# Kernel optimization log

Hardware: AMD Instinct MI355X
Metric: run time of the kernel (lower is better)

Reference implementation:

```python
"""Hybrid bidirectional encoder trunk (4 post-norm DeepNorm layers), run on two request batches with the same weights.

Layer i uses token mixer (i mod 3): 0 = bidirectional RG-LRU (Griffin recurrent block), 1 = bidirectional Mamba-2 SSD,
2 = 2-D neighbourhood attention over a GRID_W-wide token grid. Every layer is followed by a squared-ReLU MLP.
Each sub-layer: x <- LayerNorm(ALPHA * x + f(x)).
Inputs : x_prompt (BATCH, SEQ, D_MODEL), x_sample (DEC_BATCH, DEC_SEQ, D_MODEL), weights stacked per mixer type.
Outputs: (y_prompt (BATCH, SEQ, D_MODEL), y_sample (DEC_BATCH, DEC_SEQ, D_MODEL)).
"""
import math
import jax, jax.numpy as jnp
from jax import lax
import numpy as np

D_MODEL = 2048
BATCH = 8
SEQ = 2048
DEPTH = 4
DEC_BATCH = 4
DEC_SEQ = 8192

N_MIXERS = 3
N_RG_LAYERS = (DEPTH + 2) // 3
N_SSD_LAYERS = (DEPTH + 1) // 3
N_NA_LAYERS = DEPTH // 3
ALPHA = (2 * DEPTH) ** 0.25
BETA = (8 * DEPTH) ** -0.25
LN_EPS = 1e-5
CONV_W = 4
CONV_PAD_L = 1
LRU_W = D_MODEL
LRU_BLOCKS = 8
LRU_BW = LRU_W // LRU_BLOCKS
LRU_C = 8.0
SSD_D_INNER = 2 * D_MODEL
SSD_HEAD_DIM = 64
SSD_HEADS = SSD_D_INNER // SSD_HEAD_DIM
SSD_GROUPS = 8
SSD_STATE = 128
SSD_CHUNK = 128
SSD_CONV_DIM = SSD_D_INNER + 2 * SSD_GROUPS * SSD_STATE
SSD_IN_DIM = SSD_D_INNER + SSD_CONV_DIM + 2 * SSD_HEADS
GRID_W = 64
WIN_H = 8
WIN_W = 16
NA_HEAD_DIM = 128
NA_HEADS = D_MODEL // NA_HEAD_DIM
NA_QBLK = WIN_W
NA_KBLK = 2 * WIN_W
NA_NBLK = GRID_W // NA_QBLK
MLP_HIDDEN = 4 * D_MODEL


def layer_norm(x, g, b):
    xf = x.astype(jnp.float32)
    mu = jnp.mean(xf, axis=-1, keepdims=True)
    xc = xf - mu
    var = jnp.mean(xc * xc, axis=-1, keepdims=True)
    return (xc * lax.rsqrt(var + LN_EPS) * g + b).astype(x.dtype)


def centred_dwconv(x, w, b):
    L = x.shape[1]
    xp = jnp.pad(x, ((0, 0), (CONV_PAD_L, CONV_W - 1 - CONV_PAD_L), (0, 0)))
    y = b
    for k in range(CONV_W):
        y = y + xp[:, k:k + L] * w[k]
    return y


def _lin_combine(left, right):
    a1, b1 = left
    a2, b2 = right
    return a1 * a2, a2 * b1 + b2


def linear_scan(a, b, reverse):
    if reverse:
        a, b = jnp.flip(a, axis=1), jnp.flip(b, axis=1)
    _, h = lax.associative_scan(_lin_combine, (a, b), axis=1)
    return jnp.flip(h, axis=1) if reverse else h


def rglru_mixer(x, w_in, conv_w, conv_b, w_a, b_a, w_x, b_x, lam, w_out):
    bsz, L, _ = x.shape
    gate, u = jnp.split(x @ w_in, 2, axis=-1)
    gate = jax.nn.gelu(gate)
    u = centred_dwconv(u, conv_w, conv_b)
    ub = u.reshape(bsz, L, LRU_BLOCKS, LRU_BW)
    h = jnp.zeros((bsz, L, LRU_W), jnp.float32)
    for d in range(2):
        r = jax.nn.sigmoid(jnp.einsum('blnk,nkj->blnj', ub, w_a[d]).reshape(bsz, L, LRU_W) + b_a[d])
        i = jax.nn.sigmoid(jnp.einsum('blnk,nkj->blnj', ub, w_x[d]).reshape(bsz, L, LRU_W) + b_x[d])
        log_a = -LRU_C * r.astype(jnp.float32) * jax.nn.softplus(-lam[d].astype(jnp.float32))
        a = jnp.exp(log_a)
        inp = jnp.sqrt(-jnp.expm1(2.0 * log_a)) * (i * u).astype(jnp.float32)
        h = h + linear_scan(a, inp, reverse=(d == 1))
    y = (h * gate.astype(jnp.float32)).astype(x.dtype)
    return y @ w_out


def ssd_chunked(xs, dt, A, B, C):
    """Forward SSD: h_t = exp(dt_t A) h_{t-1} + dt_t x_t B_t^T, y_t = h_t C_t.
    xs (b,L,H,P), dt (b,L,H), A (H,), B/C (b,L,G,N) -> (b,L,H,P) float32."""
    bsz, L, H, P = xs.shape
    G, N = B.shape[-2:]
    Hg = H // G
    nc = L // SSD_CHUNK
    f32 = jnp.float32
    x = xs.astype(f32).reshape(bsz, nc, SSD_CHUNK, G, Hg, P)
    dt = dt.astype(f32).reshape(bsz, nc, SSD_CHUNK, G, Hg)
    B = B.astype(f32).reshape(bsz, nc, SSD_CHUNK, G, N)
    C = C.astype(f32).reshape(bsz, nc, SSD_CHUNK, G, N)
    xdt = x * dt[..., None]
    a_cum = jnp.cumsum(dt * A.astype(f32).reshape(G, Hg), axis=2)
    causal = jnp.tril(jnp.ones((SSD_CHUNK, SSD_CHUNK), dtype=bool))
    seg = a_cum[:, :, :, None] - a_cum[:, :, None, :]
    decay = jnp.exp(jnp.where(causal[:, :, None, None], seg, -jnp.inf))
    cb = jnp.einsum('bclgn,bcsgn->bclsg', C, B)
    y_diag = jnp.einsum('bclsgh,bcsghp->bclghp', cb[..., None] * decay, xdt)
    decay_end = jnp.exp(a_cum[:, :, -1:] - a_cum)
    states = jnp.einsum('bclgn,bclghp->bcghpn', B, xdt * decay_end[..., None])
    chunk_decay = jnp.exp(a_cum[:, :, -1])

    def carry_step(h, inp):
        st, dec = inp
        return h * dec[..., None, None] + st, h

    h0 = jnp.zeros((bsz, G, Hg, P, N), f32)
    _, h_in = lax.scan(carry_step, h0, (jnp.moveaxis(states, 1, 0), jnp.moveaxis(chunk_decay, 1, 0)))
    h_in = jnp.moveaxis(h_in, 0, 1)
    y_off = jnp.einsum('bclgn,bcghpn->bclghp', C, h_in) * jnp.exp(a_cum)[..., None]
    return (y_diag + y_off).reshape(bsz, L, H, P)


def ssd_mixer(x, w_in, conv_w, conv_b, dt_bias, a_log, d_skip, norm_g, w_out):
    bsz, L, _ = x.shape
    f32 = jnp.float32
    proj = x @ w_in
    z, xbc, dt = jnp.split(proj, [SSD_D_INNER, SSD_D_INNER + SSD_CONV_DIM], axis=-1)
    xbc = jax.nn.silu(centred_dwconv(xbc, conv_w, conv_b))
    xs, Bm, Cm = jnp.split(xbc, [SSD_D_INNER, SSD_D_INNER + SSD_GROUPS * SSD_STATE], axis=-1)
    xs = xs.reshape(bsz, L, SSD_HEADS, SSD_HEAD_DIM)
    Bm = Bm.reshape(bsz, L, SSD_GROUPS, SSD_STATE)
    Cm = Cm.reshape(bsz, L, SSD_GROUPS, SSD_STATE)
    dt = jax.nn.softplus(dt.astype(f32).reshape(bsz, L, 2, SSD_HEADS) + dt_bias.astype(f32))
    A = -jnp.exp(a_log.astype(f32))
    flip = lambda t: jnp.flip(t, axis=1)
    y_f = ssd_chunked(xs, dt[:, :, 0], A[0], Bm, Cm)
    y_b = flip(ssd_chunked(flip(xs), flip(dt[:, :, 1]), A[1], flip(Bm), flip(Cm)))
    y = y_f + y_b + xs.astype(f32) * d_skip.astype(f32)[:, None]
    y = y.reshape(bsz, L, SSD_D_INNER) * jax.nn.silu(z.astype(f32))
    yg = y.reshape(bsz, L, SSD_GROUPS, SSD_D_INNER // SSD_GROUPS)
    yg = yg * lax.rsqrt(jnp.mean(yg * yg, axis=-1, keepdims=True) + LN_EPS)
    y = (yg.reshape(bsz, L, SSD_D_INNER) * norm_g).astype(x.dtype)
    return y @ w_out


def natten_mixer(x, w_qkv, b_qkv, rpb, w_out):
    bsz, L, _ = x.shape
    rows = L // GRID_W
    kh = min(WIN_H, rows)
    qkv = (x @ w_qkv + b_qkv).reshape(bsz, rows, GRID_W, 3, NA_HEADS, NA_HEAD_DIM)
    q = qkv[:, :, :, 0] * (NA_HEAD_DIM ** -0.5)
    k = qkv[:, :, :, 1]
    v = qkv[:, :, :, 2]
    qcol = np.arange(GRID_W).reshape(NA_NBLK, NA_QBLK)
    kstart = np.clip(np.arange(NA_NBLK) * NA_QBLK - WIN_W // 2, 0, GRID_W - NA_KBLK)
    kcol = kstart[:, None] + np.arange(NA_KBLK)
    wstart = np.clip(qcol - WIN_W // 2, 0, GRID_W - WIN_W)
    col_ok = (kcol[:, None, :] >= wstart[..., None]) & (kcol[:, None, :] < wstart[..., None] + WIN_W)
    dx_idx = np.clip(kcol[:, None, :] - qcol[:, :, None] + WIN_W - 1, 0, 2 * WIN_W - 2)
    col_bias = jnp.transpose(rpb[:, :, dx_idx], (0, 2, 3, 1, 4)).astype(jnp.float32)
    kc = k[:, :, kcol]
    vc = v[:, :, kcol]
    q = q.reshape(bsz, rows, NA_NBLK, NA_QBLK, NA_HEADS, NA_HEAD_DIM)

    def row_block(r):
        rs = jnp.clip(r - kh // 2, 0, rows - kh)
        kr = lax.dynamic_slice_in_dim(kc, rs, kh, axis=1)
        vr = lax.dynamic_slice_in_dim(vc, rs, kh, axis=1)
        qr = lax.dynamic_index_in_dim(q, r, axis=1, keepdims=False)
        s = jnp.einsum('bjqhd,bkjchd->bhjqkc', qr, kr).astype(jnp.float32)
        dy_idx = rs + jnp.arange(kh) - r + (WIN_H - 1)
        s = s + jnp.take(col_bias, dy_idx, axis=3)[None]
        s = jnp.where(col_ok[:, :, None, :], s, -jnp.inf)
        p = jax.nn.softmax(s.reshape(bsz, NA_HEADS, NA_NBLK, NA_QBLK, kh * NA_KBLK), axis=-1)
        p = p.reshape(s.shape).astype(vr.dtype)
        return jnp.einsum('bhjqkc,bkjchd->bjqhd', p, vr)

    o = lax.map(row_block, jnp.arange(rows))
    o = jnp.moveaxis(o, 0, 1).reshape(bsz, L, D_MODEL)
    return o @ w_out


def sq_relu_mlp(x, w_up, w_down):
    return jnp.square(jax.nn.relu(x @ w_up)) @ w_down


def setup_inputs(seed: int = 0) -> dict:
    key = jax.random.key(seed)
    ks = iter(jax.random.split(key, 32))
    f32 = jnp.float32

    def nrm(shape, fan_in, scale=1.0):
        return jax.random.normal(next(ks), shape, f32) * (scale * fan_in ** -0.5)

    def small(shape, s=0.01):
        return jax.random.normal(next(ks), shape, f32) * s

    x_prompt = jax.random.normal(next(ks), (BATCH, SEQ, D_MODEL), f32)
    x_sample = jax.random.normal(next(ks), (DEC_BATCH, DEC_SEQ, D_MODEL), f32)
    nR, nS, nN = N_RG_LAYERS, N_SSD_LAYERS, N_NA_LAYERS
    rg_w_in = nrm((nR, D_MODEL, 2 * LRU_W), D_MODEL)
    rg_conv_w = nrm((nR, CONV_W, LRU_W), CONV_W)
    rg_conv_b = small((nR, LRU_W))
    rg_w_a = nrm((nR, 2, LRU_BLOCKS, LRU_BW, LRU_BW), LRU_BW)
    rg_b_a = small((nR, 2, LRU_W))
    rg_w_x = nrm((nR, 2, LRU_BLOCKS, LRU_BW, LRU_BW), LRU_BW)
    rg_b_x = small((nR, 2, LRU_W))
    a0 = jax.random.uniform(next(ks), (nR, 2, LRU_W), f32, minval=0.9, maxval=0.999)
    s0 = a0 ** (1.0 / LRU_C)
    rg_lambda = jnp.log(s0) - jnp.log1p(-s0)
    rg_w_out = nrm((nR, LRU_W, D_MODEL), LRU_W, BETA)
    ssd_w_in = nrm((nS, D_MODEL, SSD_IN_DIM), D_MODEL)
    ssd_conv_w = nrm((nS, CONV_W, SSD_CONV_DIM), CONV_W)
    ssd_conv_b = small((nS, SSD_CONV_DIM))
    dt0 = jnp.exp(jax.random.uniform(next(ks), (nS, 2, SSD_HEADS), f32, minval=math.log(1e-3), maxval=math.log(1e-1)))
    ssd_dt_bias = dt0 + jnp.log(-jnp.expm1(-dt0))
    ssd_a_log = jnp.log(jax.random.uniform(next(ks), (nS, 2, SSD_HEADS), f32, minval=1.0, maxval=16.0))
    ssd_d = 1.0 + small((nS, SSD_HEADS))
    ssd_norm_g = 1.0 + small((nS, SSD_D_INNER))
    ssd_w_out = nrm((nS, SSD_D_INNER, D_MODEL), SSD_D_INNER, BETA)
    na_w_qkv = nrm((nN, D_MODEL, 3 * D_MODEL), D_MODEL)
    na_b_qkv = small((nN, 3 * D_MODEL))
    na_rpb = small((nN, NA_HEADS, 2 * WIN_H - 1, 2 * WIN_W - 1), 0.02)
    na_w_out = nrm((nN, D_MODEL, D_MODEL), D_MODEL, BETA)
    mlp_w_up = nrm((DEPTH, D_MODEL, MLP_HIDDEN), D_MODEL)
    mlp_w_down = nrm((DEPTH, MLP_HIDDEN, D_MODEL), MLP_HIDDEN, BETA)
    ln1_g = 1.0 + small((DEPTH, D_MODEL))
    ln1_b = small((DEPTH, D_MODEL))
    ln2_g = 1.0 + small((DEPTH, D_MODEL))
    ln2_b = small((DEPTH, D_MODEL))
    return {"x_prompt": x_prompt, "x_sample": x_sample,
            "rg_w_in": rg_w_in, "rg_conv_w": rg_conv_w, "rg_conv_b": rg_conv_b,
            "rg_w_a": rg_w_a, "rg_b_a": rg_b_a, "rg_w_x": rg_w_x, "rg_b_x": rg_b_x,
            "rg_lambda": rg_lambda, "rg_w_out": rg_w_out,
            "ssd_w_in": ssd_w_in, "ssd_conv_w": ssd_conv_w, "ssd_conv_b": ssd_conv_b,
            "ssd_dt_bias": ssd_dt_bias, "ssd_a_log": ssd_a_log, "ssd_d": ssd_d,
            "ssd_norm_g": ssd_norm_g, "ssd_w_out": ssd_w_out,
            "na_w_qkv": na_w_qkv, "na_b_qkv": na_b_qkv, "na_rpb": na_rpb, "na_w_out": na_w_out,
            "mlp_w_up": mlp_w_up, "mlp_w_down": mlp_w_down,
            "ln1_g": ln1_g, "ln1_b": ln1_b, "ln2_g": ln2_g, "ln2_b": ln2_b}


def reference(x_prompt, x_sample,
              rg_w_in, rg_conv_w, rg_conv_b, rg_w_a, rg_b_a, rg_w_x, rg_b_x, rg_lambda, rg_w_out,
              ssd_w_in, ssd_conv_w, ssd_conv_b, ssd_dt_bias, ssd_a_log, ssd_d, ssd_norm_g, ssd_w_out,
              na_w_qkv, na_b_qkv, na_rpb, na_w_out,
              mlp_w_up, mlp_w_down,
              ln1_g, ln1_b, ln2_g, ln2_b):
    def trunk(x):
        for i in range(DEPTH):
            kind = i % N_MIXERS
            j = i // N_MIXERS
            if kind == 0:
                h = rglru_mixer(x, rg_w_in[j], rg_conv_w[j], rg_conv_b[j], rg_w_a[j], rg_b_a[j],
                                rg_w_x[j], rg_b_x[j], rg_lambda[j], rg_w_out[j])
            elif kind == 1:
                h = ssd_mixer(x, ssd_w_in[j], ssd_conv_w[j], ssd_conv_b[j], ssd_dt_bias[j],
                              ssd_a_log[j], ssd_d[j], ssd_norm_g[j], ssd_w_out[j])
            else:
                h = natten_mixer(x, na_w_qkv[j], na_b_qkv[j], na_rpb[j], na_w_out[j])
            x = layer_norm(ALPHA * x + h, ln1_g[i], ln1_b[i])
            x = layer_norm(ALPHA * x + sq_relu_mlp(x, mlp_w_up[i], mlp_w_down[i]), ln2_g[i], ln2_b[i])
        return x

    y_prompt = trunk(x_prompt)
    y_sample = trunk(x_sample)
    return (y_prompt, y_sample)
```

## Files before the change

### kernel.hip

```cpp
#include <hip/hip_runtime.h>
#include <cstdio>
#include <cstdint>

#ifndef MK_N_LAUNCHES
#define MK_N_LAUNCHES 1
#endif
#ifndef MK_CHECK
#define MK_CHECK 0
#endif

#define LAS __attribute__((address_space(3)))
#define GAS __attribute__((address_space(1)))
typedef unsigned short bf16;
typedef short bf16x8 __attribute__((ext_vector_type(8)));
typedef short s16x4 __attribute__((ext_vector_type(4)));
typedef float f32x2 __attribute__((ext_vector_type(2)));
typedef float f32x4 __attribute__((ext_vector_type(4)));
typedef float f32x16 __attribute__((ext_vector_type(16)));
typedef unsigned u32x2 __attribute__((ext_vector_type(2)));
typedef unsigned u32x4 __attribute__((ext_vector_type(4)));
typedef __bf16 bf16x2_t __attribute__((ext_vector_type(2)));
typedef short v4i16_t __attribute__((ext_vector_type(4)));
typedef GAS unsigned gu32;

constexpr int D = 2048, TG = 8192, NGROUP = 6, DEPTH = 4, NWAVES = 8, NTHR = 512;
constexpr int HID = 8192;
constexpr int SSD_DI = 4096, SSD_NH = 64, SSD_NG = 8, SSD_NS = 128, SSD_CH = 128, SSD_XBC = 6144, SSD_NIN = 10368, SSD_NIN_PAD = 10496;
constexpr int NA_H = 16, NA_HD = 128;
constexpr float ALPHA = 1.681792830507429f, LN_EPS = 1e-5f;

constexpr size_t MiB = 1u << 20;
constexpr size_t WS_CTL = 0, CTL_ZERO_BYTES = 256 * 1024;
constexpr size_t WS_W = 1 * MiB;
constexpr size_t W_RGIN = 0;
constexpr size_t W_RGGATE = W_RGIN + 2ull * 4096 * 2048;
constexpr size_t W_RGOUT = W_RGGATE + 2ull * 32 * 256 * 256;
constexpr size_t W_SSDIN = W_RGOUT + 2ull * 2048 * 2048;
constexpr size_t W_SSDOUT = W_SSDIN + (size_t)SSD_NIN_PAD * 2048;
constexpr size_t W_NAQKV = W_SSDOUT + 2048ull * 4096;
constexpr size_t W_NAOUT = W_NAQKV + 6144ull * 2048;
constexpr size_t W_UP = W_NAOUT + 2048ull * 2048;
constexpr size_t W_DOWN = W_UP + 4ull * 8192 * 2048;
constexpr size_t W_END = W_DOWN + 4ull * 8192 * 2048;
constexpr size_t WS_SCR = ((WS_W + W_END * 2 + MiB - 1) / MiB) * MiB;
constexpr size_t S_XB = 0;
constexpr size_t S_YB = 32 * MiB;
constexpr size_t S_MIX = 96 * MiB;
constexpr size_t S_HID = S_MIX;
constexpr size_t S_RG_GATE = S_MIX, S_RG_URAW = S_MIX + 32 * MiB, S_RG_U = S_MIX + 64 * MiB, S_RG_LA = S_MIX + 96 * MiB  , S_RG_INP = S_MIX + 160 * MiB  ;
constexpr size_t S_RG_HEND = S_MIX + 224 * MiB, S_RG_PROD = S_MIX + 226 * MiB, S_RG_HIN = S_MIX + 228 * MiB;
constexpr size_t S_SSD_ZS = S_MIX, S_SSD_XBCR = S_MIX + 64 * MiB, S_SSD_XT = S_MIX + 160 * MiB, S_SSD_BM = S_MIX + 224 * MiB, S_SSD_CM = S_MIX + 240 * MiB;
constexpr size_t S_SSD_DT = S_MIX + 256 * MiB, S_SSD_DEC = S_MIX + 260 * MiB, S_SSD_ST = S_MIX + 261 * MiB;
constexpr size_t S_NA_Q = S_MIX, S_NA_K = S_MIX + 32 * MiB, S_NA_V = S_MIX + 64 * MiB;
constexpr size_t S_END = S_MIX + 389 * MiB;
constexpr size_t WS_NEED = WS_SCR + S_END;

constexpr int CW_BAR = 4096;
constexpr int CW_CHK = 1024;
constexpr size_t WS_SPT = 512 * 1024;

constexpr int RING_BYTES = 131072;
constexpr int LDSCTL_OFF = RING_BYTES, MISC_OFF = LDSCTL_OFF + 320;
constexpr int LDS_BYTES = 147456;

#define RLX_AGENT __ATOMIC_RELAXED, __HIP_MEMORY_SCOPE_AGENT
#define LDS_WAIT() asm volatile("s_waitcnt lgkmcnt(0)" ::: "memory")
#define VM_WAIT() asm volatile("s_waitcnt vmcnt(0)" ::: "memory")
__device__ __forceinline__ unsigned pk2(float lo, float hi) { f32x2 v = {lo, hi}; bf16x2_t b = __builtin_convertvector(v, bf16x2_t); return __builtin_bit_cast(unsigned, b); }
__device__ __forceinline__ float bflo(unsigned w) { return __uint_as_float(w << 16); }
__device__ __forceinline__ float bfhi(unsigned w) { return __uint_as_float(w & 0xffff0000u); }
__device__ __forceinline__ float bf2f(bf16 b) { return __uint_as_float(((unsigned)b) << 16); }
__device__ __forceinline__ float frcp_(float x) { return __builtin_amdgcn_rcpf(x); }
__device__ __forceinline__ float fsqrt_(float x) { return __builtin_amdgcn_sqrtf(x); }
__device__ __forceinline__ float sigmoidf_(float x) { return frcp_(1.0f + __expf(-x)); }
__device__ __forceinline__ float siluf_(float x) { return x * frcp_(1.0f + __expf(-x)); }
__device__ __forceinline__ float gelu_tanh_(float v) { const float u = 1.5957691216057308f * (v + 0.044715f * v * v * v); return v * frcp_(1.0f + __expf(-u)); }
__device__ __forceinline__ float softplusf_(float v) { return v > 20.f ? v : log1pf(__expf(v)); }
__device__ __forceinline__ float shfl_lane(float v, int srclane) { return __int_as_float(__builtin_amdgcn_ds_bpermute(srclane << 2, __float_as_int(v))); }
__device__ __forceinline__ float wave_sum(float v, int lane) {
#pragma unroll
    for (int o = 1; o < 64; o <<= 1) v += shfl_lane(v, lane ^ o);
    return v;
}

#define XB_TMO      128
#define XB_XCNT(j)  (256  + 64 * (j))
#define XB_XSUB(j)  (1280 + 64 * (j))
#define XB_XGEN(j)  (2304 + 64 * (j))
#define XB_TOP      3328
#define XB_TOPGEN   3392
#define XCD_BAR_WORDS 3456
#define XB_SPIN_CAP (1u << 22)

__device__ __forceinline__ unsigned xb_ld(unsigned* p)              { return __hip_atomic_load(p, __ATOMIC_RELAXED, __HIP_MEMORY_SCOPE_AGENT); }
__device__ __forceinline__ unsigned xb_add(unsigned* p, unsigned v) { return __hip_atomic_fetch_add(p, v, __ATOMIC_RELAXED, __HIP_MEMORY_SCOPE_AGENT); }
__device__ __forceinline__ unsigned xb_xcc_id() { return (unsigned)__builtin_amdgcn_s_getreg((3 << 11) | 20) & 0xFu; }
#define XB_SPIN(cond, bar) do { unsigned _sp = 0; while (cond) { __builtin_amdgcn_s_sleep(1); \
    if ((++_sp & 255u) == 0u) { if (xb_ld(&(bar)[XB_TMO])) break; if (_sp > XB_SPIN_CAP) { atomicAdd(&(bar)[XB_TMO], 1u); break; } } } } while (0)

struct XcdBarrier { unsigned* bar; unsigned x; volatile LAS unsigned* st; };

__device__ __forceinline__ XcdBarrier xcd_barrier_post(unsigned* bar, volatile LAS unsigned* st) {
    XcdBarrier b; b.bar = bar; b.x = xb_xcc_id(); b.st = st;
    if (threadIdx.x == 0) (void)xb_add(&bar[XB_XCNT(b.x)], 1u);
    return b;
}
__device__ __forceinline__ void xcd_barrier_complete(unsigned* bar, unsigned x, unsigned& nloc, unsigned& nx) {
    const unsigned G = gridDim.x * gridDim.y * gridDim.z;
    unsigned sum, cnt, mine, sp = 0u;
    for (;;) {
        sum = 0u; cnt = 0u; mine = 0u;
#pragma unroll
        for (unsigned j = 0; j < 16; ++j) { const unsigned c = xb_ld(&bar[XB_XCNT(j)]); sum += c; cnt += (c > 0u) ? 1u : 0u; mine = (j == x) ? c : mine; }
        if (sum == G) break;
        __builtin_amdgcn_s_sleep(1);
        if ((++sp & 255u) == 0u) { if (xb_ld(&bar[XB_TMO])) break; if (sp > XB_SPIN_CAP) { atomicAdd(&bar[XB_TMO], 1u); break; } }
    }
    nloc = mine > 0u ? mine : 1u; nx = cnt > 0u ? cnt : 1u;
}
__device__ __forceinline__ void xcd_barrier(const XcdBarrier& b) {
    asm volatile("s_waitcnt vmcnt(0)" ::: "memory");
    __syncthreads();
    if (threadIdx.x == 0) {
        unsigned* bar = b.bar;
        __builtin_amdgcn_s_waitcnt(0);
        unsigned nloc = b.st[0], nx = b.st[1];
        if (nloc == 0u) { xcd_barrier_complete(bar, b.x, nloc, nx); b.st[0] = nloc; b.st[1] = nx; }
        const unsigned old = xb_add(&bar[XB_XSUB(b.x)], 1u);
        const unsigned gen = old / nloc;
        if (old + 1u == (gen + 1u) * nloc) {
            __builtin_amdgcn_fence(__ATOMIC_RELEASE, "agent");
            asm volatile("s_waitcnt vmcnt(0)" ::: "memory");
            const unsigned og = xb_add(&bar[XB_TOP], 1u);
            const unsigned tg = og / nx;
            if (og + 1u == (tg + 1u) * nx) xb_add(&bar[XB_TOPGEN], 1u);
            else XB_SPIN(xb_ld(&bar[XB_TOPGEN]) == tg, bar);
            __builtin_amdgcn_fence(__ATOMIC_ACQUIRE, "agent");
            xb_add(&bar[XB_XGEN(b.x)], 1u);
            asm volatile("s_waitcnt vmcnt(0)" ::: "memory");
        } else {
            XB_SPIN(xb_ld(&bar[XB_XGEN(b.x)]) == gen, bar);
            __builtin_amdgcn_fence(__ATOMIC_ACQUIRE, "agent");
            asm volatile("s_waitcnt vmcnt(0)" ::: "memory");
        }
    }
    __syncthreads();
}

namespace pg8 {
constexpr int BM = 256, BK = 64, HALF = 128, HTB = HALF * BK * 2, STAGE_BYTES = 8 * HTB, NXCD = 8, WGM = 8;
__host__ __device__ __forceinline__ int lds_byte(int r, int c) { const int st = (r >> 4) * 2 + (c >> 5), rr = r & 15, cc = c & 31, ob = rr * 64 + cc * 2; return st * 1024 + (ob ^ (((ob >> 9) & 1) << 5)); }
__host__ __device__ __forceinline__ void stage_rc(int b, int& R, int& C) { const int st = b / 1024, sb = b % 1024, swz = sb ^ (((sb >> 9) & 1) << 5); R = (st >> 1) * 16 + swz / 64; C = (st & 1) * 32 + (swz % 64) / 2; }
__host__ __device__ __forceinline__ int perm32(int rho) { const int n = rho >> 4, i = rho & 15; return 8 * (i >> 2) + 4 * n + (i & 3); }

struct Unit { int pm, pn; };
struct Gemm { const bf16* A; const bf16* Bt; int lda, ldb, K, mode; };
__device__ __forceinline__ const char* a_base(const Gemm& g, const Unit& u) { return (const char*)(g.A + (size_t)u.pm * BM * g.lda + (g.mode == 1 ? ((u.pn >> 1) & 7) * 256 : 0)); }
__device__ __forceinline__ const char* b_base(const Gemm& g, const Unit& u) { return (const char*)(g.Bt + (size_t)u.pn * BM * g.ldb); }

struct StaticOrder {
    int nM, nN, nwg, G, c;
    __host__ __device__ void init(int M, int N, int G_, int c_) { nM = M / BM; nN = N / BM; nwg = nM * nN; G = G_; c = c_; }
    __host__ __device__ bool next(int i, Unit& u) const {
        const long L = (long)i * G + c; if (L >= nwg) return false;
        int wgid = (int)L; { const int q = nwg / NXCD, r = nwg % NXCD, xcd = wgid % NXCD, off = wgid / NXCD; wgid = (xcd < r ? xcd * (q + 1) : r * (q + 1) + (xcd - r) * q) + off; }
        const int nig = WGM * nN, gid = wgid / nig, fm = gid * WGM, gsz = (nM - fm) < WGM ? (nM - fm) : WGM;
        u.pm = fm + ((wgid % nig) % gsz); u.pn = (wgid % nig) / gsz; return true;
    }
};

template <class Epi, bool ALIGN_EPI = true, bool SP2 = true>
__device__ __forceinline__ void gemm_phase(LAS unsigned char* lds, const Gemm g, const StaticOrder& S, const Epi& E) {
    int tid_o = threadIdx.x; asm volatile("" : "+v"(tid_o));
    const int tid = tid_o, wid = __builtin_amdgcn_readfirstlane(tid >> 6), lane = tid & 63, wr = wid >> 2, wc = wid & 3, fr = lane & 15, fq = lane >> 4;
    const int K = g.K, nt = K / BK;
    unsigned voffA[2], voffB[2];
#pragma unroll
    for (int i = 0; i < 2; ++i) { int R, C; stage_rc(tid * 16 + i * 8192, R, C); const int Rb = Epi::PERM ? ((R & ~31) + perm32(R & 31)) : R;
        voffA[i] = (unsigned)(R * g.lda + C) * 2u; voffB[i] = (unsigned)(Rb * g.ldb + C) * 2u; }
    const size_t kstep = (size_t)(BK * 2);
    const size_t hstepA = (size_t)HALF * g.lda * 2, hstepB = (size_t)HALF * g.ldb * 2;
    const unsigned ldsw = (unsigned)wid * 1024u;
    const int aoff = lds_byte(wr * 64 + fr, fq * 8), boff = lds_byte(wc * 32 + fr, fq * 8);
#define PG8_SA(b, h) (((b) * 2 + (h)) * HTB)
#define PG8_SB(b, h) ((4 + (b) * 2 + (h)) * HTB)
#define PG8_STAGE(bufoff, gbase, voff) do { _Pragma("unroll") for (int _i = 0; _i < 2; ++_i) \
        __builtin_amdgcn_global_load_lds((const unsigned*)((const char*)(gbase) + (voff)[_i]), (LAS unsigned*)(lds + (bufoff) + ldsw + _i * 8192), 16, 0, 0); } while (0)
#define PG8_LDA(dst, b, h) do { _Pragma("unroll") for (int m = 0; m < 4; ++m) _Pragma("unroll") for (int k = 0; k < 2; ++k) dst[m][k] = *(const LAS bf16x8*)(lds + PG8_SA(b, h) + aoff + m * 2048 + k * 1024); } while (0)
#define PG8_LDB(dst, b, h) do { _Pragma("unroll") for (int n = 0; n < 2; ++n) _Pragma("unroll") for (int k = 0; k < 2; ++k) dst[n][k] = *(const LAS bf16x8*)(lds + PG8_SB(b, h) + boff + n * 2048 + k * 1024); } while (0)
#define PG8_MMA(ai, bj, At, Bt) do { __builtin_amdgcn_s_setprio(1); _Pragma("unroll") for (int m = 0; m < 4; ++m) _Pragma("unroll") for (int n = 0; n < 2; ++n) _Pragma("unroll") for (int k = 0; k < 2; ++k) \
        acc[ai][bj][m][n] = __builtin_amdgcn_mfma_f32_16x16x32_bf16(Bt[n][k], At[m][k], acc[ai][bj][m][n], 0, 0, 0); __builtin_amdgcn_s_setprio(0); } while (0)
#define PG8_WAIT_V(n) asm volatile("s_waitcnt vmcnt(" #n ")" ::: "memory")
#define PG8_WAIT_L(n) asm volatile("s_waitcnt lgkmcnt(" #n ")" ::: "memory")
#define PG8_BAR __builtin_amdgcn_s_barrier()
#define PG8_SCHED __builtin_amdgcn_sched_barrier(0)
    Unit cur, nxt; int ui = 0;
    if (!S.next(0, cur)) return;
    f32x4 acc[2][2][4][2];
#pragma unroll
    for (int a = 0; a < 2; ++a)
#pragma unroll
        for (int b = 0; b < 2; ++b)
#pragma unroll
            for (int m = 0; m < 4; ++m)
#pragma unroll
                for (int n = 0; n < 2; ++n) acc[a][b][m][n] = (f32x4){0.f, 0.f, 0.f, 0.f};
    bf16x8 At[4][2], B0[2][2], B1[2][2];
    const char* cA = a_base(g, cur); const char* cB = b_base(g, cur);
    if constexpr (SP2) {
        PG8_STAGE(PG8_SB(0, 0), cB, voffB); PG8_STAGE(PG8_SB(0, 1), cB + hstepB, voffB); PG8_STAGE(PG8_SA(0, 0), cA, voffA); PG8_STAGE(PG8_SA(0, 1), cA + hstepA, voffA);
        if (wr == 1) PG8_BAR;
        PG8_WAIT_V(2); PG8_BAR;
        PG8_STAGE(PG8_SB(1, 0), cB + kstep, voffB); PG8_STAGE(PG8_SA(1, 0), cA + kstep, voffA); PG8_STAGE(PG8_SB(1, 1), cB + hstepB + kstep, voffB);
        PG8_WAIT_V(6); PG8_BAR;
    } else {
        PG8_STAGE(PG8_SB(0, 0), cB, voffB); PG8_STAGE(PG8_SA(0, 0), cA, voffA); PG8_STAGE(PG8_SB(0, 1), cB + hstepB, voffB); PG8_STAGE(PG8_SA(0, 1), cA + hstepA, voffA);
        if (wr == 1) PG8_BAR;
        PG8_WAIT_V(4); PG8_BAR;
        PG8_STAGE(PG8_SB(1, 0), cB + kstep, voffB); PG8_STAGE(PG8_SA(1, 0), cA + kstep, voffA); PG8_STAGE(PG8_SB(1, 1), cB + hstepB + kstep, voffB);
        PG8_WAIT_V(6); PG8_BAR;
    }
    for (;;) {
        const bool has_next = S.next(ui + 1, nxt);
        const char* nA = has_next ? a_base(g, nxt) : cA; const char* nB = has_next ? b_base(g, nxt) : cB;
#pragma unroll 1
        for (int t = 0; t < nt; t += 2) {
            const bool last = (t == nt - 2);
            const char* a1 = cA + (size_t)(t + 1) * kstep;
            const char* a2 = last ? nA : cA + (size_t)(t + 2) * kstep; const char* b2 = last ? nB : cB + (size_t)(t + 2) * kstep;
            const char* a3 = a2 + kstep; const char* b3 = b2 + kstep;
            if constexpr (SP2) {
            PG8_LDB(B0, 0, 0); PG8_LDB(B1, 0, 1); PG8_SCHED; PG8_LDA(At, 0, 0); PG8_STAGE(PG8_SA(1, 1), a1 + hstepA, voffA);
            PG8_WAIT_V(8); PG8_WAIT_L(0); PG8_BAR; PG8_MMA(0, 0, At, B0); PG8_MMA(0, 1, At, B1); PG8_BAR; PG8_SCHED;
            PG8_LDA(At, 0, 1); PG8_STAGE(PG8_SB(0, 0), b2, voffB); PG8_STAGE(PG8_SB(0, 1), b2 + hstepB, voffB); PG8_STAGE(PG8_SA(0, 0), a2, voffA);
            PG8_WAIT_V(8); PG8_WAIT_L(0); PG8_BAR; PG8_MMA(1, 0, At, B0); PG8_MMA(1, 1, At, B1); PG8_BAR; PG8_SCHED;
            PG8_LDB(B0, 1, 0); PG8_LDB(B1, 1, 1); PG8_SCHED; PG8_LDA(At, 1, 0); PG8_STAGE(PG8_SA(0, 1), a2 + hstepA, voffA);
            PG8_WAIT_V(8); PG8_WAIT_L(0); PG8_BAR; PG8_MMA(0, 0, At, B0); PG8_MMA(0, 1, At, B1); PG8_BAR; PG8_SCHED;
            PG8_LDA(At, 1, 1); PG8_STAGE(PG8_SB(1, 0), b3, voffB); PG8_STAGE(PG8_SB(1, 1), b3 + hstepB, voffB); PG8_STAGE(PG8_SA(1, 0), a3, voffA);
            PG8_WAIT_V(8); PG8_WAIT_L(0); PG8_BAR; PG8_MMA(1, 0, At, B0); PG8_MMA(1, 1, At, B1); PG8_BAR; PG8_SCHED;
            } else {
            PG8_LDB(B0, 0, 0); PG8_SCHED; PG8_LDA(At, 0, 0); PG8_STAGE(PG8_SA(1, 1), a1 + hstepA, voffA);
            PG8_WAIT_L(8); PG8_BAR; PG8_WAIT_L(0); PG8_MMA(0, 0, At, B0); PG8_BAR; PG8_SCHED;
            PG8_LDB(B1, 0, 1); PG8_STAGE(PG8_SB(0, 0), b2, voffB);
            PG8_BAR; PG8_WAIT_L(0); PG8_MMA(0, 1, At, B1); PG8_BAR;
            PG8_LDA(At, 0, 1); PG8_STAGE(PG8_SA(0, 0), a2, voffA);
            PG8_BAR; PG8_WAIT_L(0); PG8_MMA(1, 0, At, B0); PG8_BAR; PG8_SCHED;
            PG8_STAGE(PG8_SB(0, 1), b2 + hstepB, voffB);
            PG8_WAIT_V(6); PG8_BAR; PG8_MMA(1, 1, At, B1); PG8_BAR;
            PG8_LDB(B0, 1, 0); PG8_SCHED; PG8_LDA(At, 1, 0); PG8_STAGE(PG8_SA(0, 1), a2 + hstepA, voffA);
            PG8_WAIT_L(8); PG8_BAR; PG8_WAIT_L(0); PG8_MMA(0, 0, At, B0); PG8_BAR; PG8_SCHED;
            PG8_LDB(B1, 1, 1); PG8_STAGE(PG8_SB(1, 0), b3, voffB);
            PG8_BAR; PG8_WAIT_L(0); PG8_MMA(0, 1, At, B1); PG8_BAR;
            PG8_LDA(At, 1, 1); PG8_STAGE(PG8_SA(1, 0), a3, voffA);
            PG8_BAR; PG8_WAIT_L(0); PG8_MMA(1, 0, At, B0); PG8_BAR; PG8_SCHED;
            PG8_STAGE(PG8_SB(1, 1), b3 + hstepB, voffB);
            PG8_WAIT_V(6); PG8_BAR; PG8_MMA(1, 1, At, B1); PG8_BAR;
            }
        }
        if constexpr (ALIGN_EPI) { if (wr == 0) PG8_BAR; }
        E(acc, cur, wr, wc, fr, fq);
        if (!has_next) break;
#pragma unroll
        for (int a = 0; a < 2; ++a)
#pragma unroll
            for (int b = 0; b < 2; ++b)
#pragma unroll
                for (int m = 0; m < 4; ++m)
#pragma unroll
                    for (int n = 0; n < 2; ++n) acc[a][b][m][n] = (f32x4){0.f, 0.f, 0.f, 0.f};
        cur = nxt; cA = nA; cB = nB; ++ui;
        if constexpr (ALIGN_EPI) { if (wr == 1) PG8_BAR; }
    }
    PG8_WAIT_V(0);
    if constexpr (!ALIGN_EPI) { if (wr == 0) PG8_BAR; }
    PG8_BAR;
#undef PG8_SA
#undef PG8_SB
#undef PG8_STAGE
#undef PG8_LDA
#undef PG8_LDB
#undef PG8_MMA
#undef PG8_WAIT_V
#undef PG8_WAIT_L
#undef PG8_BAR
#undef PG8_SCHED
}

typedef f32x4 AccT[2][2][4][2];
struct EpiResid {
    static constexpr bool PERM = false;
    float* X; int ldc; float alpha;
    __device__ __forceinline__ void operator()(const AccT& acc, const Unit& u, int wr, int wc, int fr_in, int fq_in) const {
        int fr = fr_in, fq = fq_in; asm volatile("" : "+v"(fr), "+v"(fq));
        const int row0 = u.pm * BM + wr * 64 + fr, col0 = u.pn * BM + wc * 32 + 4 * fq;
#pragma unroll
        for (int ai = 0; ai < 2; ++ai)
#pragma unroll
            for (int m = 0; m < 4; ++m) { float* rowp = X + (size_t)(row0 + ai * HALF + m * 16) * ldc + col0;
                f32x4 xv[2][2];
#pragma unroll
                for (int bj = 0; bj < 2; ++bj)
#pragma unroll
                    for (int n = 0; n < 2; ++n) xv[bj][n] = *(const f32x4*)(rowp + bj * HALF + n * 16);
#pragma unroll
                for (int bj = 0; bj < 2; ++bj)
#pragma unroll
                    for (int n = 0; n < 2; ++n) *(f32x4*)(rowp + bj * HALF + n * 16) = xv[bj][n] * alpha + acc[ai][bj][m][n]; }
    }
};
struct EpiRelu2 {
    static constexpr bool PERM = true;
    bf16* O; int ldc;
    __device__ __forceinline__ void operator()(const AccT& acc, const Unit& u, int wr, int wc, int fr_in, int fq_in) const {
        int fr = fr_in, fq = fq_in; asm volatile("" : "+v"(fr), "+v"(fq));
        const int row0 = u.pm * BM + wr * 64 + fr, col0 = u.pn * BM + wc * 32 + 8 * fq;
#pragma unroll
        for (int ai = 0; ai < 2; ++ai)
#pragma unroll
            for (int m = 0; m < 4; ++m) { bf16* rowp = O + (size_t)(row0 + ai * HALF + m * 16) * ldc + col0;
#pragma unroll
                for (int bj = 0; bj < 2; ++bj) { f32x4 v0 = acc[ai][bj][m][0], v1 = acc[ai][bj][m][1];
#pragma unroll
                    for (int j = 0; j < 4; ++j) { const float a = fmaxf(v0[j], 0.f), b = fmaxf(v1[j], 0.f); v0[j] = a * a; v1[j] = b * b; }
                    u32x4 w; w.x = pk2(v0[0], v0[1]); w.y = pk2(v0[2], v0[3]); w.z = pk2(v1[0], v1[1]); w.w = pk2(v1[2], v1[3]);
                    *(u32x4*)(rowp + bj * HALF) = w; } }
    }
};
struct EpiRgIn {
    static constexpr bool PERM = true;
    bf16* GATE; bf16* URAW;
    __device__ __forceinline__ void operator()(const AccT& acc, const Unit& u, int wr, int wc, int fr_in, int fq_in) const {
        int fr = fr_in, fq = fq_in; asm volatile("" : "+v"(fr), "+v"(fq));
        const bool isg = u.pn < 8; bf16* base = isg ? GATE : URAW;
        const int row0 = u.pm * BM + wr * 64 + fr, col0 = (u.pn & 7) * BM + wc * 32 + 8 * fq;
#pragma unroll
        for (int ai = 0; ai < 2; ++ai)
#pragma unroll
            for (int m = 0; m < 4; ++m) { bf16* rowp = base + (size_t)(row0 + ai * HALF + m * 16) * D + col0;
#pragma unroll
                for (int bj = 0; bj < 2; ++bj) { f32x4 v0 = acc[ai][bj][m][0], v1 = acc[ai][bj][m][1];
                    if (isg) {
#pragma unroll
                        for (int j = 0; j < 4; ++j) { v0[j] = gelu_tanh_(v0[j]); v1[j] = gelu_tanh_(v1[j]); } }
                    u32x4 w; w.x = pk2(v0[0], v0[1]); w.y = pk2(v0[2], v0[3]); w.z = pk2(v1[0], v1[1]); w.w = pk2(v1[2], v1[3]);
                    *(u32x4*)(rowp + bj * HALF) = w; } }
    }
};
struct EpiRgGates {
    static constexpr bool PERM = true;
    const bf16* U; bf16* LA; bf16* INP; const float* ba; const float* bx; const float* spt;
    __device__ __forceinline__ void operator()(const AccT& acc, const Unit& u, int wr, int wc, int fr_in, int fq_in) const {
        int fr = fr_in, fq = fq_in; asm volatile("" : "+v"(fr), "+v"(fq));
        const int d = u.pn >> 4, nb = (u.pn >> 1) & 7, half = u.pn & 1;
        const int c0 = nb * 256 + half * 128 + wc * 32 + 8 * fq;
        const int row0 = u.pm * BM + wr * 64 + fr;
        bf16* la = LA + (size_t)d * TG * D; bf16* inp = INP + (size_t)d * TG * D;
#pragma unroll
        for (int n = 0; n < 2; ++n) {
            const f32x4 pba = *(const f32x4*)(ba + d * D + c0 + 4 * n), pbx = *(const f32x4*)(bx + d * D + c0 + 4 * n), psp = *(const f32x4*)(spt + d * D + c0 + 4 * n);
#pragma unroll
            for (int ai = 0; ai < 2; ++ai)
#pragma unroll
                for (int m = 0; m < 4; ++m) { const size_t off = (size_t)(row0 + ai * HALF + m * 16) * D + c0 + 4 * n;
                    const u32x2 uw = *(const u32x2*)(U + off);
                    const float uv[4] = {bflo(uw.x), bfhi(uw.x), bflo(uw.y), bfhi(uw.y)};
                    float lv[4], iv[4];
#pragma unroll
                    for (int j = 0; j < 4; ++j) { const float r = sigmoidf_(acc[ai][0][m][n][j] + pba[j]); const float ig = sigmoidf_(acc[ai][1][m][n][j] + pbx[j]);
                        const float l = r * psp[j]; const float a2 = __expf(2.0f * l); lv[j] = l; iv[j] = fsqrt_(fmaxf(1.0f - a2, 0.f)) * ig * uv[j]; }
                    u32x2 w; w.x = pk2(lv[0], lv[1]); w.y = pk2(lv[2], lv[3]); *(u32x2*)(la + off) = w;
                    u32x2 v; v.x = pk2(iv[0], iv[1]); v.y = pk2(iv[2], iv[3]); *(u32x2*)(inp + off) = v; }
            asm volatile("" ::: "memory");
        }
    }
};
struct EpiSsdIn {
    static constexpr bool PERM = true;
    bf16* ZS; bf16* XBCR; float* DT; const float* dtb;
    __device__ __forceinline__ void operator()(const AccT& acc, const Unit& u, int wr, int wc, int fr_in, int fq_in) const {
        int fr = fr_in, fq = fq_in; asm volatile("" : "+v"(fr), "+v"(fq));
        const int row0 = u.pm * BM + wr * 64 + fr, cw = wc * 32 + 8 * fq;
        if (u.pn < 40) {
            const bool isz = u.pn < 16; bf16* base = isz ? ZS + (size_t)u.pn * BM : XBCR + (size_t)(u.pn - 16) * BM; const int ldc = isz ? SSD_DI : SSD_XBC;
#pragma unroll
            for (int ai = 0; ai < 2; ++ai)
#pragma unroll
                for (int m = 0; m < 4; ++m) { bf16* rowp = base + (size_t)(row0 + ai * HALF + m * 16) * ldc + cw;
#pragma unroll
                    for (int bj = 0; bj < 2; ++bj) { f32x4 v0 = acc[ai][bj][m][0], v1 = acc[ai][bj][m][1];
                        if (isz) {
#pragma unroll
                            for (int j = 0; j < 4; ++j) { v0[j] = siluf_(v0[j]); v1[j] = siluf_(v1[j]); } }
                        u32x4 w; w.x = pk2(v0[0], v0[1]); w.y = pk2(v0[2], v0[3]); w.z = pk2(v1[0], v1[1]); w.w = pk2(v1[2], v1[3]);
                        *(u32x4*)(rowp + bj * HALF) = w; } }
        } else {
            f32x4 b0 = *(const f32x4*)(dtb + cw), b1 = *(const f32x4*)(dtb + cw + 4);
#pragma unroll
            for (int ai = 0; ai < 2; ++ai)
#pragma unroll
                for (int m = 0; m < 4; ++m) { float* rowp = DT + (size_t)(row0 + ai * HALF + m * 16) * 128 + cw;
                    f32x4 v0 = acc[ai][0][m][0] + b0, v1 = acc[ai][0][m][1] + b1;
#pragma unroll
                    for (int j = 0; j < 4; ++j) { v0[j] = softplusf_(v0[j]); v1[j] = softplusf_(v1[j]); }
                    *(f32x4*)(rowp) = v0; *(f32x4*)(rowp + 4) = v1; }
        }
    }
};
struct EpiQkv {
    static constexpr bool PERM = true;
    bf16* Q; const float* bias;
    __device__ __forceinline__ void operator()(const AccT& acc, const Unit& u, int wr, int wc, int fr_in, int fq_in) const {
        int fr = fr_in, fq = fq_in; asm volatile("" : "+v"(fr), "+v"(fq));
        const int t = u.pn >> 3; bf16* base = Q + (size_t)t * TG * D; const float sc = t == 0 ? 0.08838834764831845f : 1.0f;
        const int row0 = u.pm * BM + wr * 64 + fr, col0 = (u.pn & 7) * BM + wc * 32 + 8 * fq, bcol0 = u.pn * BM + wc * 32 + 8 * fq;
#pragma unroll
        for (int bj = 0; bj < 2; ++bj) {
            const f32x4 bv0 = *(const f32x4*)(bias + bcol0 + bj * HALF), bv1 = *(const f32x4*)(bias + bcol0 + bj * HALF + 4);
#pragma unroll
            for (int ai = 0; ai < 2; ++ai)
#pragma unroll
                for (int m = 0; m < 4; ++m) { bf16* rowp = base + (size_t)(row0 + ai * HALF + m * 16) * D + col0;
                    const f32x4 v0 = (acc[ai][bj][m][0] + bv0) * sc, v1 = (acc[ai][bj][m][1] + bv1) * sc;
                    u32x4 w; w.x = pk2(v0[0], v0[1]); w.y = pk2(v0[2], v0[3]); w.z = pk2(v1[0], v1[1]); w.w = pk2(v1[2], v1[3]);
                    *(u32x4*)(rowp + bj * HALF) = w; }
            asm volatile("" ::: "memory");
        }
    }
};
}

struct Frame {
    LAS unsigned char* lds;
    int tid, lane, wave, G, gw, ngw;
};

__device__ __forceinline__ Frame phase_frame(const Frame& F0) {
    Frame F = F0; int t = threadIdx.x; asm volatile("" : "+v"(t));
    F.tid = t; F.lane = t & 63; F.wave = __builtin_amdgcn_readfirstlane(t >> 6); F.gw = blockIdx.x * NWAVES + F.wave; return F;
}
__device__ __forceinline__ void transpose_item(const float* W, int ldw, bf16* WT, int ldt, int k0, int n0, int drow0, LAS float* scr, int lane) {
#pragma unroll 8
    for (int i = 0; i < 32; ++i) { const int kk = 2 * i + (lane >> 5); scr[kk * 33 + (lane & 31)] = W[(size_t)(k0 + kk) * ldw + n0 + (lane & 31)]; }
    LDS_WAIT(); asm volatile("" ::: "memory");
    const int c = lane & 7;
#pragma unroll
    for (int j = 0; j < 4; ++j) { const int n = (lane >> 3) + 8 * j; const LAS float* s = scr + (8 * c) * 33 + n;
        u32x4 o; o.x = pk2(s[0 * 33], s[1 * 33]); o.y = pk2(s[2 * 33], s[3 * 33]); o.z = pk2(s[4 * 33], s[5 * 33]); o.w = pk2(s[6 * 33], s[7 * 33]);
        *(GAS u32x4*)(WT + (size_t)(drow0 + n) * ldt + k0 + 8 * c) = o; }
    LDS_WAIT(); asm volatile("" ::: "memory");
}
__device__ __forceinline__ void conv_matrix(const Frame& F, const float* W, int K, int N, bf16* WT, LAS float* scr) {
    const int nblk = N / 32, nitems = (K / 64) * nblk;
    for (int it = F.gw; it < nitems; it += F.ngw) { const int kb = it / nblk, nb = it % nblk; transpose_item(W, N, WT, K, 64 * kb, 32 * nb, 32 * nb, scr, F.lane); }
}
__device__ __forceinline__ void p_prologue(const Frame& F0, const float* const* in, bf16* Wb, float* spt) {
    const Frame F = phase_frame(F0);
    LAS float* scr = (LAS float*)(F.lds + F.wave * 16384);
    for (int l = 0; l < 2; ++l) {
        conv_matrix(F, in[2] + (size_t)l * 2048 * 4096, 2048, 4096, Wb + W_RGIN + (size_t)l * 4096 * 2048, scr);
        conv_matrix(F, in[10] + (size_t)l * 2048 * 2048, 2048, 2048, Wb + W_RGOUT + (size_t)l * 2048 * 2048, scr);
    }
    for (int it = F.gw; it < 2 * 2 * 16 * 32; it += F.ngw) {
        const int sub = it & 31, mat = it >> 5;
        const int dn = mat & 15, ax = (mat >> 4) & 1, l = mat >> 5;
        const int kb = sub >> 3, nb = sub & 7, j0 = 32 * nb;
        const float* W = in[ax ? 7 : 5] + ((size_t)(l * 16 + dn)) * 65536;
        bf16* WT = Wb + W_RGGATE + (size_t)l * 32 * 65536 + (size_t)(dn * 2 + (j0 >> 7)) * 65536;
        transpose_item(W, 256, WT, 256, 64 * kb, j0, (j0 & 127) + 128 * ax, scr, F.lane);
    }
    for (int i = F.gw * 64 + F.lane; i < 2 * 2 * 2048; i += F.ngw * 64) spt[i] = -8.0f * softplusf_(-in[9][i]);
    conv_matrix(F, in[11], 2048, SSD_NIN, Wb + W_SSDIN, scr);
    { u32x4* z = (u32x4*)(Wb + W_SSDIN + (size_t)SSD_NIN * 2048); const int n16 = (SSD_NIN_PAD - SSD_NIN) * 2048 / 8;
      for (int i = F.gw * 64 + F.lane; i < n16; i += F.ngw * 64) z[i] = (u32x4){0u, 0u, 0u, 0u}; }
    conv_matrix(F, in[18], 4096, 2048, Wb + W_SSDOUT, scr);
    conv_matrix(F, in[19], 2048, 6144, Wb + W_NAQKV, scr);
    conv_matrix(F, in[22], 2048, 2048, Wb + W_NAOUT, scr);
    for (int l = 0; l < 4; ++l) {
        conv_matrix(F, in[23] + (size_t)l * 2048 * 8192, 2048, 8192, Wb + W_UP + (size_t)l * 8192 * 2048, scr);
        conv_matrix(F, in[24] + (size_t)l * 8192 * 2048, 8192, 2048, Wb + W_DOWN + (size_t)l * 2048 * 8192, scr);
    }
}

__device__ __forceinline__ void p_copy(const Frame& F0, const float* src, float* X, bf16* XB) {
    const Frame F = phase_frame(F0);
    const int n4 = TG * D / 4;
    for (int i = F.gw * 64 + F.lane; i < n4; i += F.ngw * 64) { const f32x4 v = ((const f32x4*)src)[i]; ((f32x4*)X)[i] = v; u32x2 w; w.x = pk2(v.x, v.y); w.y = pk2(v.z, v.w); ((u32x2*)XB)[i] = w; }
}
__device__ __forceinline__ void p_ln(const Frame& F0, float* X, bf16* XB, const float* g, const float* b) {
    const Frame F = phase_frame(F0);
    for (int m = F.gw; m < TG; m += F.ngw) {
        f32x4* xr = (f32x4*)(X + (size_t)m * D) + F.lane;
        f32x4 v[8]; float s = 0.f;
#pragma unroll
        for (int j = 0; j < 8; ++j) { v[j] = xr[64 * j]; s += (v[j].x + v[j].y) + (v[j].z + v[j].w); }
        const float mean = wave_sum(s, F.lane) * (1.f / D); float s2 = 0.f;
#pragma unroll
        for (int j = 0; j < 8; ++j) { v[j] = v[j] - mean; s2 += (v[j].x * v[j].x + v[j].y * v[j].y) + (v[j].z * v[j].z + v[j].w * v[j].w); }
        const float rstd = rsqrtf(wave_sum(s2, F.lane) * (1.f / D) + LN_EPS);
        u32x2* o8 = (u32x2*)(XB + (size_t)m * D) + F.lane;
#pragma unroll
        for (int j = 0; j < 8; ++j) { const f32x4 gg = ((const f32x4*)g)[F.lane + 64 * j], bb = ((const f32x4*)b)[F.lane + 64 * j];
            const f32x4 y = v[j] * rstd * gg + bb; xr[64 * j] = y; u32x2 w; w.x = pk2(y.x, y.y); w.y = pk2(y.z, y.w); o8[64 * j] = w; }
    }
}

template <int MODE>
__device__ __forceinline__ void p_conv(const Frame& F0, const bf16* in, int C, int L, const float* cw, const float* cb, bf16* out0, bf16* out1, bf16* out2) {
    const Frame F = phase_frame(F0);
    const int ncb = C / 512, nitems = (TG / 16) * ncb;
    for (int it = F.gw; it < nitems; it += F.ngw) {
        const int cbk = it % ncb, run = it / ncb, t0 = run * 16, c0 = cbk * 512 + F.lane * 8;
        const int tl = t0 % L;
        float w[4][8], bias[8];
#pragma unroll
        for (int k = 0; k < 4; ++k) { const f32x4 a = *(const f32x4*)(cw + (size_t)k * C + c0), b = *(const f32x4*)(cw + (size_t)k * C + c0 + 4);
            w[k][0] = a.x; w[k][1] = a.y; w[k][2] = a.z; w[k][3] = a.w; w[k][4] = b.x; w[k][5] = b.y; w[k][6] = b.z; w[k][7] = b.w; }
        { const f32x4 a = *(const f32x4*)(cb + c0), b = *(const f32x4*)(cb + c0 + 4); bias[0] = a.x; bias[1] = a.y; bias[2] = a.z; bias[3] = a.w; bias[4] = b.x; bias[5] = b.y; bias[6] = b.z; bias[7] = b.w; }
        u32x4 rows[19];
#pragma unroll
        for (int i = 0; i < 19; ++i) { const int tt = tl - 1 + i; const bool ok = (tt >= 0) && (tt < L);
            rows[i] = ok ? *(const u32x4*)(in + (size_t)(t0 - 1 + i) * C + c0) : (u32x4){0u, 0u, 0u, 0u}; }
        unsigned outw[16][4];
#pragma unroll
        for (int i = 0; i < 16; ++i) {
            float y[8];
#pragma unroll
            for (int j = 0; j < 8; ++j) y[j] = bias[j];
#pragma unroll
            for (int k = 0; k < 4; ++k) { const u32x4 r = rows[i + k];
                y[0] += w[k][0] * bflo(r.x); y[1] += w[k][1] * bfhi(r.x); y[2] += w[k][2] * bflo(r.y); y[3] += w[k][3] * bfhi(r.y);
                y[4] += w[k][4] * bflo(r.z); y[5] += w[k][5] * bfhi(r.z); y[6] += w[k][6] * bflo(r.w); y[7] += w[k][7] * bfhi(r.w); }
            if (MODE == 1) {
#pragma unroll
                for (int j = 0; j < 8; ++j) y[j] = siluf_(y[j]); }
            outw[i][0] = pk2(y[0], y[1]); outw[i][1] = pk2(y[2], y[3]); outw[i][2] = pk2(y[4], y[5]); outw[i][3] = pk2(y[6], y[7]);
        }
        if (MODE == 0 || c0 >= 4096) {
            bf16* ob; int ldo, cc;
            if (MODE == 0) { ob = out0; ldo = C; cc = c0; } else if (c0 < 5120) { ob = out1; ldo = 1024; cc = c0 - 4096; } else { ob = out2; ldo = 1024; cc = c0 - 5120; }
#pragma unroll
            for (int i = 0; i < 16; ++i) *(u32x4*)(ob + (size_t)(t0 + i) * ldo + cc) = (u32x4){outw[i][0], outw[i][1], outw[i][2], outw[i][3]};
        } else {
            const int chunk = t0 >> 7, s0 = t0 & 127, head = c0 >> 6, p0 = c0 & 63;
            bf16* xb = out0 + ((size_t)(chunk * 64 + head) * 64 + p0) * 128 + s0;
#pragma unroll
            for (int j = 0; j < 8; ++j) {
                unsigned e[8];
#pragma unroll
                for (int q = 0; q < 8; ++q) { const unsigned a = outw[2 * q][j >> 1], b = outw[2 * q + 1][j >> 1];
                    e[q] = (j & 1) ? ((a >> 16) | (b & 0xffff0000u)) : ((a & 0xffffu) | (b << 16)); }
                *(u32x4*)(xb + (size_t)j * 128) = (u32x4){e[0], e[1], e[2], e[3]}; *(u32x4*)(xb + (size_t)j * 128 + 8) = (u32x4){e[4], e[5], e[6], e[7]};
            }
        }
    }
}

__device__ __forceinline__ void p_rg_scan_a(const Frame& F0, const bf16* LA, const bf16* INP, float* HEND, float* PROD) {
    const Frame F = phase_frame(F0);
    for (int it = F.gw; it < 128 * 2 * 4; it += F.ngw) {
        const int cb = it & 3, d = (it >> 2) & 1, ck = it >> 3, c0 = cb * 512 + F.lane * 8;
        const bf16* la = LA + (size_t)d * TG * D + (size_t)ck * 64 * D + c0; const bf16* ip = INP + (size_t)d * TG * D + (size_t)ck * 64 * D + c0;
        float h[8], ls[8];
#pragma unroll
        for (int j = 0; j < 8; ++j) { h[j] = 0.f; ls[j] = 0.f; }
#pragma unroll 8
        for (int i = 0; i < 64; ++i) { const int t = d ? 63 - i : i;
            const u32x4 lw = *(const u32x4*)(la + (size_t)t * D), iw = *(const u32x4*)(ip + (size_t)t * D);
            const float l[8] = {bflo(lw.x), bfhi(lw.x), bflo(lw.y), bfhi(lw.y), bflo(lw.z), bfhi(lw.z), bflo(lw.w), bfhi(lw.w)};
            const float x[8] = {bflo(iw.x), bfhi(iw.x), bflo(iw.y), bfhi(iw.y), bflo(iw.z), bfhi(iw.z), bflo(iw.w), bfhi(iw.w)};
#pragma unroll
            for (int j = 0; j < 8; ++j) { h[j] = __expf(l[j]) * h[j] + x[j]; ls[j] += l[j]; } }
        float* he = HEND + ((size_t)ck * 2 + d) * D + c0; float* pr = PROD + ((size_t)ck * 2 + d) * D + c0;
        *(f32x4*)he = (f32x4){h[0], h[1], h[2], h[3]}; *(f32x4*)(he + 4) = (f32x4){h[4], h[5], h[6], h[7]};
        *(f32x4*)pr = (f32x4){__expf(ls[0]), __expf(ls[1]), __expf(ls[2]), __expf(ls[3])}; *(f32x4*)(pr + 4) = (f32x4){__expf(ls[4]), __expf(ls[5]), __expf(ls[6]), __expf(ls[7])};
    }
}
__device__ __forceinline__ void p_rg_scan_b(const Frame& F0, const float* HEND, const float* PROD, float* HIN, int L) {
    const Frame F = phase_frame(F0);
    const int nck = L / 64, nseq = TG / L, total = nseq * 2 * D;
    for (int e = F.gw * 64 + F.lane; e < total; e += F.ngw * 64) {
        const int c = e % D, d = (e / D) & 1, sq = e / (2 * D);
        float h = 0.f;
        for (int k = 0; k < nck; ++k) { const int ck = sq * nck + (d ? nck - 1 - k : k); const size_t o = ((size_t)ck * 2 + d) * D + c;
            const float p = PROD[o], he = HEND[o]; HIN[o] = h; h = p * h + he; }
    }
}
__device__ __forceinline__ void p_rg_scan_c(const Frame& F0, const bf16* LA, const bf16* INP, const float* HIN, const bf16* GATE, bf16* Y) {
    const Frame F = phase_frame(F0);
    for (int it = F.gw; it < 128 * 16; it += F.ngw) {
        const int cb = it & 15, ck = it >> 4, c0 = cb * 128 + F.lane * 2;
        const size_t base = (size_t)ck * 64 * D + c0;
        const unsigned* la0 = (const unsigned*)(LA + base); const unsigned* ip0 = (const unsigned*)(INP + base);
        const unsigned* la1 = (const unsigned*)(LA + (size_t)TG * D + base); const unsigned* ip1 = (const unsigned*)(INP + (size_t)TG * D + base);
        const unsigned* gt = (const unsigned*)(GATE + base); unsigned* yo = (unsigned*)(Y + base);
        f32x2 hf[64];
        { const f32x2 hi = *(const f32x2*)(HIN + ((size_t)ck * 2 + 0) * D + c0); float h0 = hi.x, h1 = hi.y;
#pragma unroll
          for (int t = 0; t < 64; ++t) { const unsigned lw = la0[(size_t)t * (D / 2)], iw = ip0[(size_t)t * (D / 2)];
              h0 = __expf(bflo(lw)) * h0 + bflo(iw); h1 = __expf(bfhi(lw)) * h1 + bfhi(iw); hf[t] = (f32x2){h0, h1}; } }
        { const f32x2 hi = *(const f32x2*)(HIN + ((size_t)ck * 2 + 1) * D + c0); float h0 = hi.x, h1 = hi.y;
#pragma unroll
          for (int i = 0; i < 64; ++i) { const int t = 63 - i; const unsigned lw = la1[(size_t)t * (D / 2)], iw = ip1[(size_t)t * (D / 2)], gw = gt[(size_t)t * (D / 2)];
              h0 = __expf(bflo(lw)) * h0 + bflo(iw); h1 = __expf(bfhi(lw)) * h1 + bfhi(iw);
              yo[(size_t)t * (D / 2)] = pk2((hf[t].x + h0) * bflo(gw), (hf[t].y + h1) * bfhi(gw)); } }
    }
}

constexpr int PB = 272;
__device__ __forceinline__ s16x4 tr_read(const LAS unsigned char* p) { return __builtin_bit_cast(s16x4, __builtin_amdgcn_ds_read_tr16_b64_v4i16((LAS v4i16_t*)p)); }
__device__ __forceinline__ bf16x8 cat8(s16x4 lo, s16x4 hi) { return __builtin_shufflevector(lo, hi, 0, 1, 2, 3, 4, 5, 6, 7); }
__device__ __forceinline__ bf16x8 scale8(bf16x8 v, const float* w) {
    const u32x4 u = __builtin_bit_cast(u32x4, v); u32x4 o;
    o.x = pk2(bflo(u.x) * w[0], bfhi(u.x) * w[1]); o.y = pk2(bflo(u.y) * w[2], bfhi(u.y) * w[3]); o.z = pk2(bflo(u.z) * w[4], bfhi(u.z) * w[5]); o.w = pk2(bflo(u.w) * w[6], bfhi(u.w) * w[7]);
    return __builtin_bit_cast(bf16x8, o);
}
__device__ __forceinline__ bf16x8 scale8s(bf16x8 v, float w) {
    const u32x4 u = __builtin_bit_cast(u32x4, v); u32x4 o;
    o.x = pk2(bflo(u.x) * w, bfhi(u.x) * w); o.y = pk2(bflo(u.y) * w, bfhi(u.y) * w); o.z = pk2(bflo(u.z) * w, bfhi(u.z) * w); o.w = pk2(bflo(u.w) * w, bfhi(u.w) * w);
    return __builtin_bit_cast(bf16x8, o);
}
__device__ __forceinline__ void stage_img(const Frame& F, const bf16* src, int ld, LAS unsigned char* img) {
#pragma unroll
    for (int i = 0; i < 4; ++i) { const int idx = F.tid + 512 * i, r = idx >> 4, ch = idx & 15; *(LAS u32x4*)(img + r * PB + ch * 16) = *(const u32x4*)(src + (size_t)r * ld + ch * 8); }
}
__device__ __forceinline__ void ssd_tables(const Frame& F, const float* DT, int t0, int head, float A0, float A1, LAS float* tab) {
    const int L = F.lane; const float* dp = DT + (size_t)(t0 + 2 * L) * 128 + head;
    const float a0 = dp[0], a1 = dp[128], b0 = dp[64], b1 = dp[128 + 64];
    float sa = a0 + a1, sb = b0 + b1, ia = sa, ib = sb;
#pragma unroll
    for (int o = 1; o < 64; o <<= 1) { const float xa = shfl_lane(ia, (L - o) & 63), xb = shfl_lane(ib, (L - o) & 63); if (L >= o) { ia += xa; ib += xb; } }
    const float totb = shfl_lane(ib, 63);
    const float ea = ia - sa, eb = ib - sb;
    tab[2 * L] = A0 * (ea + a0); tab[2 * L + 1] = A0 * (ea + a0 + a1);
    tab[128 + 2 * L] = A1 * (totb - eb); tab[128 + 2 * L + 1] = A1 * (totb - eb - b0);
    tab[256 + 2 * L] = a0; tab[256 + 2 * L + 1] = a1; tab[384 + 2 * L] = b0; tab[384 + 2 * L + 1] = b1;
}
__device__ __forceinline__ void p_ssd_states(const Frame& F0, const bf16* XT, const bf16* BMt, const float* DT, const float* alog, bf16* ST, float* DEC) {
    const Frame F = phase_frame(F0);
    LAS unsigned char* img = F.lds; LAS float* tab = (LAS float*)(F.lds + 36864 + F.wave * 2048);
    const int L = F.lane, h = L >> 5, l31 = L & 31, q = (L & 15) >> 2, p4 = L & 3, blk = (L >> 4) & 1;
    for (int it = blockIdx.x; it < 64 * 8; it += F.G) {
        const int c = it >> 3, g = it & 7, head = g * 8 + F.wave, t0 = c * 128;
        stage_img(F, BMt + (size_t)t0 * 1024 + g * 128, 1024, img);
        const float A0 = -__expf(alog[head]), A1 = -__expf(alog[64 + head]);
        ssd_tables(F, DT, t0, head, A0, A1, tab);
        __syncthreads();
        const float afe = tab[127], ab0 = tab[128];
        if (L == 0) { DEC[(c * 2 + 0) * 64 + head] = __expf(afe); DEC[(c * 2 + 1) * 64 + head] = __expf(ab0); }
        const bf16* xt = XT + (size_t)(c * 64 + head) * 64 * 128;
#pragma unroll 1
        for (int dir = 0; dir < 2; ++dir) {
            f32x16 acc[4][2];
#pragma unroll
            for (int a = 0; a < 4; ++a)
#pragma unroll
                for (int b = 0; b < 2; ++b)
#pragma unroll
                    for (int r = 0; r < 16; ++r) acc[a][b][r] = 0.f;
            const float eref = dir ? ab0 : afe;
#pragma unroll 2
            for (int ks = 0; ks < 8; ++ks) {
                const int s0 = 16 * ks + 8 * h;
                float w[8];
#pragma unroll
                for (int j = 0; j < 8; ++j) w[j] = __expf(eref - tab[dir * 128 + s0 + j]) * tab[256 + dir * 128 + s0 + j];
                bf16x8 bfr[2];
#pragma unroll
                for (int pt = 0; pt < 2; ++pt) bfr[pt] = scale8(*(const bf16x8*)(xt + (size_t)(32 * pt + l31) * 128 + s0), w);
#pragma unroll
                for (int nt = 0; nt < 4; ++nt) {
                    const LAS unsigned char* ad = img + (16 * ks + 8 * h + q) * PB + (32 * nt + 16 * blk + 4 * p4) * 2;
                    const bf16x8 afr = cat8(tr_read(ad), tr_read(ad + 4 * PB));
#pragma unroll
                    for (int pt = 0; pt < 2; ++pt) acc[nt][pt] = __builtin_amdgcn_mfma_f32_32x32x16_bf16(afr, bfr[pt], acc[nt][pt], 0, 0, 0);
                }
            }
            bf16* st = ST + ((size_t)(c * 2 + dir) * 64 + head) * 8192;
#pragma unroll
            for (int nt = 0; nt < 4; ++nt)
#pragma unroll
                for (int pt = 0; pt < 2; ++pt)
#pragma unroll
                    for (int qd = 0; qd < 4; ++qd) { u32x2 w2; w2.x = pk2(acc[nt][pt][4 * qd], acc[nt][pt][4 * qd + 1]); w2.y = pk2(acc[nt][pt][4 * qd + 2], acc[nt][pt][4 * qd + 3]);
                        *(u32x2*)(st + (size_t)(32 * pt + l31) * 128 + 32 * nt + 8 * qd + 4 * h) = w2; }
        }
        __syncthreads();
    }
}
__device__ __forceinline__ void p_ssd_rec(const Frame& F0, bf16* ST, const float* DEC, int L) {
    const Frame F = phase_frame(F0);
    const int nck = L / 128, nseq = TG / L, total = nseq * 131072;
    for (int e = F.gw * 64 + F.lane; e < total; e += F.ngw * 64) {
        const int oct = e & 1023, head = (e >> 10) & 63, dir = (e >> 16) & 1, sq = e >> 17;
        float hst[8];
#pragma unroll
        for (int j = 0; j < 8; ++j) hst[j] = 0.f;
#pragma unroll 4
        for (int k = 0; k < nck; ++k) { const int c = sq * nck + (dir ? nck - 1 - k : k);
            u32x4* p = (u32x4*)(ST + ((size_t)(c * 2 + dir) * 64 + head) * 8192 + oct * 8);
            const u32x4 v = *p; const float dec = DEC[(c * 2 + dir) * 64 + head];
            u32x4 o; o.x = pk2(hst[0], hst[1]); o.y = pk2(hst[2], hst[3]); o.z = pk2(hst[4], hst[5]); o.w = pk2(hst[6], hst[7]); *p = o;
            hst[0] = hst[0] * dec + bflo(v.x); hst[1] = hst[1] * dec + bfhi(v.x); hst[2] = hst[2] * dec + bflo(v.y); hst[3] = hst[3] * dec + bfhi(v.y);
            hst[4] = hst[4] * dec + bflo(v.z); hst[5] = hst[5] * dec + bfhi(v.z); hst[6] = hst[6] * dec + bflo(v.w); hst[7] = hst[7] * dec + bfhi(v.w); }
    }
}
__device__ __forceinline__ void p_ssd_out(const Frame& F0, const bf16* XT, const bf16* BMt, const bf16* CMt, const float* DT, const float* alog, const float* dskip, const bf16* ST,
                                          const bf16* ZS, const float* ng, bf16* Y) {
    const Frame F = phase_frame(F0);
    LAS unsigned char* imgB = F.lds; LAS unsigned char* imgC = F.lds + 34816; LAS float* tab = (LAS float*)(F.lds + 69632 + F.wave * 2048); LAS float* part = (LAS float*)(F.lds + 69632 + 16384);
    const int L0 = F.lane;
    for (int it = blockIdx.x; it < 64 * 8; it += F.G) {
        const int c = it >> 3, g = it & 7, head = g * 8 + F.wave, t0 = c * 128;
        stage_img(F, BMt + (size_t)t0 * 1024 + g * 128, 1024, imgB);
        stage_img(F, CMt + (size_t)t0 * 1024 + g * 128, 1024, imgC);
        const float A0 = -__expf(alog[head]), A1 = -__expf(alog[64 + head]), dsk = dskip[head];
        ssd_tables(F, DT, t0, head, A0, A1, tab);
        __syncthreads();
        const bf16* xt = XT + (size_t)(c * 64 + head) * 64 * 128;
#pragma unroll 1
        for (int half = 0; half < 2; ++half) {
            f32x16 acc[2][2];
#pragma unroll
            for (int a = 0; a < 2; ++a)
#pragma unroll
                for (int b = 0; b < 2; ++b)
#pragma unroll
                    for (int r = 0; r < 16; ++r) acc[a][b][r] = 0.f;
            { int L = L0; asm volatile("" : "+v"(L)); const int h = L >> 5, l31 = L & 31;
#pragma unroll 1
            for (int st = 0; st < 4; ++st) {
                bf16x8 xa[2][2];
#pragma unroll
                for (int ks = 0; ks < 2; ++ks)
#pragma unroll
                    for (int pt = 0; pt < 2; ++pt) { const bf16* xp = xt + (size_t)(32 * pt + l31) * 128 + 32 * st + 16 * ks + 4 * h;
                        const s16x4 lo = *(const s16x4*)xp, hi = *(const s16x4*)(xp + 8); xa[ks][pt] = cat8(lo, hi); }
#pragma unroll
                for (int tt = 0; tt < 2; ++tt) {
                    const int tg = 2 * half + tt;
                    f32x16 dg;
#pragma unroll
                    for (int r = 0; r < 16; ++r) dg[r] = 0.f;
#pragma unroll 2
                    for (int kn = 0; kn < 8; ++kn) { const bf16x8 a = *(const LAS bf16x8*)(imgB + (32 * st + l31) * PB + (16 * kn + 8 * h) * 2), b = *(const LAS bf16x8*)(imgC + (32 * tg + l31) * PB + (16 * kn + 8 * h) * 2);
                        dg = __builtin_amdgcn_mfma_f32_32x32x16_bf16(a, b, dg, 0, 0, 0); }
                    const int t = 32 * tg + l31; const float aft = tab[t], abt = tab[128 + t];
                    float v[16];
#pragma unroll
                    for (int qd = 0; qd < 4; ++qd) { const int sb = 32 * st + 8 * qd + 4 * h;
                        const f32x4 afs = *(const LAS f32x4*)(tab + sb), abs_ = *(const LAS f32x4*)(tab + 128 + sb), d0 = *(const LAS f32x4*)(tab + 256 + sb), d1 = *(const LAS f32x4*)(tab + 384 + sb);
#pragma unroll
                        for (int e = 0; e < 4; ++e) { const int s = sb + e; float m = 0.f;
                            if (s <= t) m += __expf(aft - afs[e]) * d0[e];
                            if (s >= t) m += __expf(abt - abs_[e]) * d1[e];
                            float x = dg[4 * qd + e] * m; if (s == t) x += dsk; v[4 * qd + e] = x; } }
                    bf16x8 gf[2];
#pragma unroll
                    for (int ks = 0; ks < 2; ++ks) { u32x4 o; o.x = pk2(v[8 * ks], v[8 * ks + 1]); o.y = pk2(v[8 * ks + 2], v[8 * ks + 3]); o.z = pk2(v[8 * ks + 4], v[8 * ks + 5]); o.w = pk2(v[8 * ks + 6], v[8 * ks + 7]); gf[ks] = __builtin_bit_cast(bf16x8, o); }
#pragma unroll
                    for (int pt = 0; pt < 2; ++pt)
#pragma unroll
                        for (int ks = 0; ks < 2; ++ks) acc[tt][pt] = __builtin_amdgcn_mfma_f32_32x32x16_bf16(xa[ks][pt], gf[ks], acc[tt][pt], 0, 0, 0);
                }
            }
            }
            { int L = L0; asm volatile("" : "+v"(L)); const int h = L >> 5, l31 = L & 31;
#pragma unroll 1
            for (int dir = 0; dir < 2; ++dir) {
                const bf16* hs = ST + ((size_t)(c * 2 + dir) * 64 + head) * 8192;
                float et[2];
#pragma unroll
                for (int tt = 0; tt < 2; ++tt) et[tt] = __expf(tab[dir * 128 + 32 * (2 * half + tt) + l31]);
#pragma unroll 2
                for (int kn = 0; kn < 8; ++kn) {
                    bf16x8 ha[2];
#pragma unroll
                    for (int pt = 0; pt < 2; ++pt) ha[pt] = *(const bf16x8*)(hs + (size_t)(32 * pt + l31) * 128 + 16 * kn + 8 * h);
#pragma unroll
                    for (int tt = 0; tt < 2; ++tt) { const bf16x8 cb = scale8s(*(const LAS bf16x8*)(imgC + (32 * (2 * half + tt) + l31) * PB + (16 * kn + 8 * h) * 2), et[tt]);
#pragma unroll
                        for (int pt = 0; pt < 2; ++pt) acc[tt][pt] = __builtin_amdgcn_mfma_f32_32x32x16_bf16(ha[pt], cb, acc[tt][pt], 0, 0, 0); }
                }
            }
            }
            { int L = L0; asm volatile("" : "+v"(L)); const int h = L >> 5, l31 = L & 31;
#pragma unroll
            for (int tt = 0; tt < 2; ++tt) { const size_t row = (size_t)(t0 + 32 * (2 * half + tt) + l31); float ssq = 0.f;
#pragma unroll
                for (int pt = 0; pt < 2; ++pt)
#pragma unroll
                    for (int qd = 0; qd < 4; ++qd) { const u32x2 z = *(const u32x2*)(ZS + row * SSD_DI + head * 64 + 32 * pt + 8 * qd + 4 * h);
                        const float y0 = acc[tt][pt][4 * qd] * bflo(z.x), y1 = acc[tt][pt][4 * qd + 1] * bfhi(z.x), y2 = acc[tt][pt][4 * qd + 2] * bflo(z.y), y3 = acc[tt][pt][4 * qd + 3] * bfhi(z.y);
                        acc[tt][pt][4 * qd] = y0; acc[tt][pt][4 * qd + 1] = y1; acc[tt][pt][4 * qd + 2] = y2; acc[tt][pt][4 * qd + 3] = y3; ssq += (y0 * y0 + y1 * y1) + (y2 * y2 + y3 * y3); }
                ssq += shfl_lane(ssq, L ^ 32);
                if (h == 0) part[F.wave * 64 + 32 * tt + l31] = ssq; }
            __syncthreads();
#pragma unroll
            for (int tt = 0; tt < 2; ++tt) { const int tl = 32 * tt + l31; const size_t row = (size_t)(t0 + 64 * half + tl); float tot = 0.f;
#pragma unroll
                for (int w = 0; w < 8; ++w) tot += part[w * 64 + tl];
                const float rstd = rsqrtf(tot * (1.0f / 512.0f) + LN_EPS);
#pragma unroll
                for (int pt = 0; pt < 2; ++pt)
#pragma unroll
                    for (int qd = 0; qd < 4; ++qd) { const int cc = head * 64 + 32 * pt + 8 * qd + 4 * h; const f32x4 gg = *(const f32x4*)(ng + cc);
                        u32x2 o; o.x = pk2(acc[tt][pt][4 * qd] * rstd * gg.x, acc[tt][pt][4 * qd + 1] * rstd * gg.y); o.y = pk2(acc[tt][pt][4 * qd + 2] * rstd * gg.z, acc[tt][pt][4 * qd + 3] * rstd * gg.w);
                        *(u32x2*)(Y + row * SSD_DI + cc) = o; } }
            }
            __syncthreads();
        }
    }
}

__device__ __forceinline__ void p_natt(const Frame& F0, const bf16* Q, const bf16* Kb, const bf16* V, const float* rpb, bf16* O, int L) {
    const Frame F = phase_frame(F0);
    LAS unsigned char* vimg = F.lds;
    LAS float* rp = (LAS float*)(F.lds + 4 * 64 * PB);
    const int Ln = F.lane, g = Ln >> 4, l15 = Ln & 15, q4 = l15 >> 2, p4 = Ln & 3;
    const int rps = L / 64, hh = F.wave >> 2, j = F.wave & 3;
    const int kstart = (j == 0) ? 0 : (j == 1 ? 8 : (j == 2 ? 24 : 32));
    for (int it = blockIdx.x; it < 128 * 8; it += F.G) {
        const int hp = it & 7, grow = it >> 3, sq = grow / rps, r = grow % rps;
        int rs = r - 4; rs = rs < 0 ? 0 : (rs > rps - 8 ? rps - 8 : rs);
        const int head = 2 * hp + hh;
        const size_t rowbase = (size_t)sq * rps * 64;
        for (int i = F.tid; i < 2 * 465; i += NTHR) { const int a = i / 465, b = i % 465; rp[a * 480 + b] = rpb[(size_t)(2 * hp + a) * 465 + b]; }
        u32x4 vreg[4];
#pragma unroll
        for (int i = 0; i < 4; ++i) { const int idx = F.tid + 512 * i, a = idx >> 10, key = (idx >> 4) & 63, ch = idx & 15;
            vreg[i] = *(const u32x4*)(V + (rowbase + (size_t)(rs + 0) * 64 + key) * D + (2 * hp + a) * 128 + ch * 8); }
#pragma unroll
        for (int i = 0; i < 4; ++i) { const int idx = F.tid + 512 * i, a = idx >> 10, key = (idx >> 4) & 63, ch = idx & 15; *(LAS u32x4*)(vimg + ((0 * 2 + a) * 64 + key) * PB + ch * 16) = vreg[i]; }
        const int qcol = 16 * j + l15;
        bf16x8 qf[4];
#pragma unroll
        for (int kd = 0; kd < 4; ++kd) qf[kd] = *(const bf16x8*)(Q + (rowbase + (size_t)r * 64 + qcol) * D + head * 128 + 32 * kd + 8 * g);
        __syncthreads();
        int wst = qcol - 8; wst = wst < 0 ? 0 : (wst > 48 ? 48 : wst);
        float sc[16][4]; float mx = -3.0e38f;
#pragma unroll
        for (int kt = 0; kt < 16; ++kt) { const int kr = kt >> 1, kc0 = kstart + 16 * (kt & 1);
            f32x4 a4 = {0.f, 0.f, 0.f, 0.f};
            const bf16* kp = Kb + (rowbase + (size_t)(rs + kr) * 64 + kc0 + l15) * D + head * 128 + 8 * g;
#pragma unroll
            for (int kd = 0; kd < 4; ++kd) { const bf16x8 kf = *(const bf16x8*)(kp + 32 * kd); a4 = __builtin_amdgcn_mfma_f32_16x16x32_bf16(kf, qf[kd], a4, 0, 0, 0); }
            const int dy = rs + kr - r + 7;
#pragma unroll
            for (int e = 0; e < 4; ++e) { const int kcol = kc0 + 4 * g + e; const bool ok = (kcol >= wst) && (kcol < wst + 16);
                int dx = kcol - qcol + 15; dx = dx < 0 ? 0 : (dx > 30 ? 30 : dx);
                const float s = ok ? a4[e] + rp[hh * 480 + dy * 31 + dx] : -3.0e38f; sc[kt][e] = s; mx = fmaxf(mx, s); } }
        mx = fmaxf(mx, shfl_lane(mx, Ln ^ 16)); mx = fmaxf(mx, shfl_lane(mx, Ln ^ 32));
        float lsum = 0.f;
#pragma unroll
        for (int kt = 0; kt < 16; ++kt)
#pragma unroll
            for (int e = 0; e < 4; ++e) { const float p = __expf(sc[kt][e] - mx); sc[kt][e] = p; lsum += p; }
        lsum += shfl_lane(lsum, Ln ^ 16); lsum += shfl_lane(lsum, Ln ^ 32);
        const float inv = 1.0f / lsum;
        f32x4 oacc[8];
#pragma unroll
        for (int dt = 0; dt < 8; ++dt) oacc[dt] = (f32x4){0.f, 0.f, 0.f, 0.f};
#pragma unroll
        for (int kk = 0; kk < 8; ++kk) {
            if (kk + 1 < 8) {
#pragma unroll
                for (int i = 0; i < 4; ++i) { const int idx = F.tid + 512 * i, a = idx >> 10, key = (idx >> 4) & 63, ch = idx & 15;
                    vreg[i] = *(const u32x4*)(V + (rowbase + (size_t)(rs + kk + 1) * 64 + key) * D + (2 * hp + a) * 128 + ch * 8); } }
            u32x4 pw; pw.x = pk2(sc[2 * kk][0], sc[2 * kk][1]); pw.y = pk2(sc[2 * kk][2], sc[2 * kk][3]); pw.z = pk2(sc[2 * kk + 1][0], sc[2 * kk + 1][1]); pw.w = pk2(sc[2 * kk + 1][2], sc[2 * kk + 1][3]);
            const bf16x8 pf = __builtin_bit_cast(bf16x8, pw);
            const LAS unsigned char* vb = vimg + (((kk & 1) * 2 + hh) * 64) * PB;
#pragma unroll
            for (int dt = 0; dt < 8; ++dt) { const LAS unsigned char* ad = vb + (kstart + 4 * g + q4) * PB + (16 * dt + 4 * p4) * 2;
                const bf16x8 vf = cat8(tr_read(ad), tr_read(ad + 16 * PB));
                oacc[dt] = __builtin_amdgcn_mfma_f32_16x16x32_bf16(vf, pf, oacc[dt], 0, 0, 0); }
            if (kk + 1 < 8) {
#pragma unroll
                for (int i = 0; i < 4; ++i) { const int idx = F.tid + 512 * i, a = idx >> 10, key = (idx >> 4) & 63, ch = idx & 15; *(LAS u32x4*)(vimg + ((((kk + 1) & 1) * 2 + a) * 64 + key) * PB + ch * 16) = vreg[i]; }
            }
            __syncthreads();
        }
        bf16* op = O + (rowbase + (size_t)r * 64 + qcol) * D + head * 128 + 4 * g;
#pragma unroll
        for (int dt = 0; dt < 8; ++dt) { u32x2 o; o.x = pk2(oacc[dt][0] * inv, oacc[dt][1] * inv); o.y = pk2(oacc[dt][2] * inv, oacc[dt][3] * inv); *(u32x2*)(op + 16 * dt) = o; }
    }
}

struct Args { const float* in[29]; float* out; unsigned char* ws; int g_lo, g_hi, l_lo, l_hi, ph, pad; };

__global__ void __launch_bounds__(NTHR, 2) enc_fwd(Args args) {
    extern __shared__ __attribute__((aligned(16))) unsigned char lds[];
    Frame F;
    F.lds = (LAS unsigned char*)lds;
    F.tid = threadIdx.x; F.lane = F.tid & 63; F.wave = __builtin_amdgcn_readfirstlane(F.tid >> 6);
    F.G = gridDim.x; F.gw = blockIdx.x * NWAVES + F.wave; F.ngw = F.G * NWAVES;
    unsigned char* ws = args.ws;
    gu32* ctl = (gu32*)(ws + WS_CTL);
    for (int u = F.tid; u < (LDS_BYTES - LDSCTL_OFF) / 4; u += NTHR) ((LAS unsigned*)(F.lds + LDSCTL_OFF))[u] = 0u;
    __syncthreads();
    const int ph = args.ph;
    XcdBarrier bar; bar.bar = (unsigned*)(ctl + CW_BAR); bar.x = 0; bar.st = nullptr;
    if (ph < 0) bar = xcd_barrier_post((unsigned*)(ctl + CW_BAR), (volatile LAS unsigned*)(F.lds + MISC_OFF) + 8);
#define RUN(k) (ph < 0 || ph == (k))
#define GRID_BAR() do { if (ph < 0) xcd_barrier(bar); } while (0)

    bf16* Wb = (bf16*)(ws + WS_W);
    unsigned char* scr = ws + WS_SCR;
    bf16* XB = (bf16*)(scr + S_XB); bf16* YB = (bf16*)(scr + S_YB); bf16* HB = (bf16*)(scr + S_HID);
    LAS unsigned char* ring = F.lds;

    if (RUN(0) && args.g_lo == 0 && args.l_lo == 0) { p_prologue(F, args.in, Wb, (float*)(ws + WS_SPT)); GRID_BAR(); }

    for (int grp = args.g_lo; grp < args.g_hi; ++grp) {
        float* X = args.out + (size_t)grp * TG * D;
        const int L = grp < 2 ? 2048 : 8192;
        if (RUN(1) && args.l_lo == 0) { const float* src = grp < 2 ? args.in[0] + (size_t)grp * TG * D : args.in[1] + (size_t)(grp - 2) * TG * D; p_copy(F, src, X, XB); GRID_BAR(); }
        for (int layer = args.l_lo; layer < args.l_hi; ++layer) {
            const int kind = layer % 3, jl = layer / 3;
            int Kout = 2048; const bf16* Wout;
            if (kind == 0) {
                bf16* GATE = (bf16*)(scr + S_RG_GATE); bf16* URAW = (bf16*)(scr + S_RG_URAW); bf16* U = (bf16*)(scr + S_RG_U); bf16* LA = (bf16*)(scr + S_RG_LA); bf16* INP = (bf16*)(scr + S_RG_INP);
                float* HEND = (float*)(scr + S_RG_HEND); float* PROD = (float*)(scr + S_RG_PROD); float* HIN = (float*)(scr + S_RG_HIN);
                if (RUN(10)) { pg8::Gemm g{XB, Wb + W_RGIN + (size_t)jl * 4096 * 2048, 2048, 2048, 2048, 0}; pg8::StaticOrder S; S.init(TG, 4096, F.G, (int)blockIdx.x);
                    pg8::EpiRgIn E{GATE, URAW}; pg8::gemm_phase<pg8::EpiRgIn>(ring, g, S, E); GRID_BAR(); }
                if (RUN(11)) { p_conv<0>(F, URAW, 2048, L, args.in[3] + (size_t)jl * 4 * 2048, args.in[4] + (size_t)jl * 2048, U, nullptr, nullptr); GRID_BAR(); }
                if (RUN(12)) { pg8::Gemm g{U, Wb + W_RGGATE + (size_t)jl * 32 * 65536, 2048, 256, 256, 1}; pg8::StaticOrder S; S.init(TG, 32 * 256, F.G, (int)blockIdx.x);
                    pg8::EpiRgGates E{U, LA, INP, args.in[6] + (size_t)jl * 2 * 2048, args.in[8] + (size_t)jl * 2 * 2048, (const float*)(ws + WS_SPT) + (size_t)jl * 2 * 2048};
                    pg8::gemm_phase<pg8::EpiRgGates>(ring, g, S, E); GRID_BAR(); }
                if (RUN(13)) { p_rg_scan_a(F, LA, INP, HEND, PROD); GRID_BAR(); }
                if (RUN(14)) { p_rg_scan_b(F, HEND, PROD, HIN, L); GRID_BAR(); }
                if (RUN(15)) { p_rg_scan_c(F, LA, INP, HIN, GATE, YB); GRID_BAR(); }
                Wout = Wb + W_RGOUT + (size_t)jl * 2048 * 2048;
            } else if (kind == 1) {
                bf16* ZS = (bf16*)(scr + S_SSD_ZS); bf16* XBCR = (bf16*)(scr + S_SSD_XBCR); bf16* XT = (bf16*)(scr + S_SSD_XT); bf16* BMt = (bf16*)(scr + S_SSD_BM); bf16* CMt = (bf16*)(scr + S_SSD_CM);
                float* DT = (float*)(scr + S_SSD_DT); float* DEC = (float*)(scr + S_SSD_DEC); bf16* ST = (bf16*)(scr + S_SSD_ST);
                if (RUN(20)) { pg8::Gemm g{XB, Wb + W_SSDIN, 2048, 2048, 2048, 0}; pg8::StaticOrder S; S.init(TG, SSD_NIN_PAD, F.G, (int)blockIdx.x);
                    pg8::EpiSsdIn E{ZS, XBCR, DT, args.in[14]}; pg8::gemm_phase<pg8::EpiSsdIn>(ring, g, S, E); GRID_BAR(); }
                if (RUN(21)) { p_conv<1>(F, XBCR, SSD_XBC, L, args.in[12], args.in[13], XT, BMt, CMt); GRID_BAR(); }
                if (RUN(22)) { p_ssd_states(F, XT, BMt, DT, args.in[15], ST, DEC); GRID_BAR(); }
                if (RUN(23)) { p_ssd_rec(F, ST, DEC, L); GRID_BAR(); }
                if (RUN(24)) { p_ssd_out(F, XT, BMt, CMt, DT, args.in[15], args.in[16], ST, ZS, args.in[17], YB); GRID_BAR(); }
                Wout = Wb + W_SSDOUT; Kout = 4096;
            } else {
                bf16* Qb = (bf16*)(scr + S_NA_Q); bf16* Kb = (bf16*)(scr + S_NA_K); bf16* Vb = (bf16*)(scr + S_NA_V);
                if (RUN(30)) { pg8::Gemm g{XB, Wb + W_NAQKV, 2048, 2048, 2048, 0}; pg8::StaticOrder S; S.init(TG, 6144, F.G, (int)blockIdx.x);
                    pg8::EpiQkv E{Qb, args.in[20]}; pg8::gemm_phase<pg8::EpiQkv>(ring, g, S, E); GRID_BAR(); }
                if (RUN(31)) { p_natt(F, Qb, Kb, Vb, args.in[21], YB, L); GRID_BAR(); }
                Wout = Wb + W_NAOUT;
            }
            if (RUN(40)) { pg8::Gemm g{YB, Wout, Kout, Kout, Kout, 0}; pg8::StaticOrder S; S.init(TG, D, F.G, (int)blockIdx.x);
                pg8::EpiResid E{X, D, ALPHA}; pg8::gemm_phase<pg8::EpiResid>(ring, g, S, E); GRID_BAR(); }
            if (RUN(41)) { p_ln(F, X, XB, args.in[25] + (size_t)layer * D, args.in[26] + (size_t)layer * D); GRID_BAR(); }
            if (RUN(42)) { pg8::Gemm g{XB, Wb + W_UP + (size_t)layer * 8192 * 2048, 2048, 2048, 2048, 0}; pg8::StaticOrder S; S.init(TG, HID, F.G, (int)blockIdx.x);
                pg8::EpiRelu2 E{HB, HID}; pg8::gemm_phase<pg8::EpiRelu2>(ring, g, S, E); GRID_BAR(); }
            if (RUN(43)) { pg8::Gemm g{HB, Wb + W_DOWN + (size_t)layer * 2048 * 8192, 8192, 8192, 8192, 0}; pg8::StaticOrder S; S.init(TG, D, F.G, (int)blockIdx.x);
                pg8::EpiResid E{X, D, ALPHA}; pg8::gemm_phase<pg8::EpiResid>(ring, g, S, E); GRID_BAR(); }
            if (RUN(44)) { p_ln(F, X, XB, args.in[27] + (size_t)layer * D, args.in[28] + (size_t)layer * D); GRID_BAR(); }
        }
    }
#undef RUN
#undef GRID_BAR
}

extern "C" void kernel_launch(void* const* d_in, const int* in_sizes, int n_in, void* d_out, int out_size, void* d_ws, size_t ws_size, hipStream_t stream) {
    static int grid = 0;
    if (grid == 0) {
        if (n_in != 29 || out_size != NGROUP * TG * D || ws_size < WS_NEED) { fprintf(stderr, "kernel_launch: unexpected problem (n_in %d, out %d, ws %zu, need %zu)\n", n_in, out_size, ws_size, (size_t)WS_NEED); grid = -1; return; }
        int dev = 0, cus = 0, per_cu = 0;
        if (hipGetDevice(&dev) != hipSuccess || hipDeviceGetAttribute(&cus, hipDeviceAttributeMultiprocessorCount, dev) != hipSuccess) { grid = -1; return; }
        if (hipFuncSetAttribute((const void*)enc_fwd, hipFuncAttributeMaxDynamicSharedMemorySize, LDS_BYTES) != hipSuccess) { fprintf(stderr, "kernel_launch: hipFuncSetAttribute failed\n"); grid = -1; return; }
        if (hipOccupancyMaxActiveBlocksPerMultiprocessor(&per_cu, (const void*)enc_fwd, NTHR, LDS_BYTES) != hipSuccess || per_cu < 1) { fprintf(stderr, "kernel_launch: occupancy query says %d\n", per_cu); }
        (void)hipGetLastError();
        grid = cus;
    }
    if (grid < 0) return;
    (void)hipMemsetAsync((char*)d_ws + WS_CTL, 0, CTL_ZERO_BYTES, stream);
    Args a{};
    for (int i = 0; i < 29; ++i) a.in[i] = (const float*)d_in[i];
    a.out = (float*)d_out; a.ws = (unsigned char*)d_ws; a.pad = 0;
#if MK_N_LAUNCHES == 1
    a.g_lo = 0; a.g_hi = NGROUP; a.l_lo = 0; a.l_hi = DEPTH; a.ph = -1;
    hipLaunchKernelGGL(enc_fwd, dim3(grid), dim3(NTHR), LDS_BYTES, stream, a);
#else
    auto launch = [&](int g, int l, int ph) { a.g_lo = g; a.g_hi = g + 1; a.l_lo = l; a.l_hi = l + 1; a.ph = ph; hipLaunchKernelGGL(enc_fwd, dim3(grid), dim3(NTHR), LDS_BYTES, stream, a); };
    launch(0, 0, 0);
    for (int g = 0; g < NGROUP; ++g) {
        launch(g, 0, 1);
        for (int l = 0; l < DEPTH; ++l) {
            const int kind = l % 3;
            if (kind == 0) for (int p = 10; p <= 15; ++p) launch(g, l, p);
            else if (kind == 1) for (int p = 20; p <= 24; ++p) launch(g, l, p);
            else for (int p = 30; p <= 31; ++p) launch(g, l, p);
            for (int p = 40; p <= 44; ++p) launch(g, l, p);
        }
    }
#endif
}
```

Before: 24.84 ms.

## Fuse residual LayerNorm into output GEMM epilogues via cross-workgroup row statistics

The two standalone LayerNorm phases after each residual GEMM are removed. The GEMM epilogue now adds the scaled residual, computes per-tile row mean and M2, publishes them through a global slot buffer with an atomic counter rendezvous, then normalises and writes both the f32 and bf16 outputs. The initial copy phase is replaced by a prologue that converts all inputs to bf16 once. The scan and recurrence loops are batched so their loads are issued ahead of the serial dependency. The rendezvous relies on exactly 256 workgroups covering all tiles concurrently and adds a spin-wait with a timeout flag, so there is a deadlock risk and the kernel now refuses other CU counts. A PROBE_MASK repeat mechanism is also added but is off by default.

```diff
diff --git a/kernel.hip b/kernel.hip
--- a/kernel.hip
+++ b/kernel.hip
@@ -31,7 +31,8 @@
 
 constexpr size_t MiB = 1u << 20;
 constexpr size_t WS_CTL = 0, CTL_ZERO_BYTES = 256 * 1024;
-constexpr size_t WS_W = 1 * MiB;
+constexpr size_t WS_XSLOT = 1 * MiB;
+constexpr size_t WS_W = 2 * MiB;
 constexpr size_t W_RGIN = 0;
 constexpr size_t W_RGGATE = W_RGIN + 2ull * 4096 * 2048;
 constexpr size_t W_RGOUT = W_RGGATE + 2ull * 32 * 256 * 256;
@@ -53,9 +54,16 @@
 constexpr size_t S_SSD_DT = S_MIX + 256 * MiB, S_SSD_DEC = S_MIX + 260 * MiB, S_SSD_ST = S_MIX + 261 * MiB;
 constexpr size_t S_NA_Q = S_MIX, S_NA_K = S_MIX + 32 * MiB, S_NA_V = S_MIX + 64 * MiB;
 constexpr size_t S_END = S_MIX + 389 * MiB;
-constexpr size_t WS_NEED = WS_SCR + S_END;
+constexpr size_t S_XB0 = S_END;
+constexpr size_t S_DUM = S_XB0 + 192 * MiB;
+#ifndef PROBE_MASK
+#define PROBE_MASK 0
+#endif
+constexpr size_t WS_NEED = WS_SCR + S_DUM + (PROBE_MASK ? 96 * MiB : 0);
 
 constexpr int CW_BAR = 4096;
+constexpr int CW_SEAM = 16384;
+constexpr int CW_TMO = 0;
 constexpr int CW_CHK = 1024;
 constexpr size_t WS_SPT = 512 * 1024;
 
@@ -258,7 +266,7 @@
             }
         }
         if constexpr (ALIGN_EPI) { if (wr == 0) PG8_BAR; }
-        E(acc, cur, wr, wc, fr, fq);
+        if constexpr (!Epi::AFTER_DRAIN) E(acc, cur, wr, wc, fr, fq);
         if (!has_next) break;
 #pragma unroll
         for (int a = 0; a < 2; ++a)
@@ -274,6 +282,7 @@
     PG8_WAIT_V(0);
     if constexpr (!ALIGN_EPI) { if (wr == 0) PG8_BAR; }
     PG8_BAR;
+    if constexpr (Epi::AFTER_DRAIN) E.fused(acc, cur, wr, wc, fr, fq, lds, wid, lane);
 #undef PG8_SA
 #undef PG8_SB
 #undef PG8_STAGE
@@ -288,7 +297,7 @@
 
 typedef f32x4 AccT[2][2][4][2];
 struct EpiResid {
-    static constexpr bool PERM = false;
+    static constexpr bool PERM = false, AFTER_DRAIN = false;
     float* X; int ldc; float alpha;
     __device__ __forceinline__ void operator()(const AccT& acc, const Unit& u, int wr, int wc, int fr_in, int fq_in) const {
         int fr = fr_in, fq = fq_in; asm volatile("" : "+v"(fr), "+v"(fq));
@@ -308,8 +317,91 @@
                     for (int n = 0; n < 2; ++n) *(f32x4*)(rowp + bj * HALF + n * 16) = xv[bj][n] * alpha + acc[ai][bj][m][n]; }
     }
 };
+struct EpiResidLn {
+    static constexpr bool PERM = false, AFTER_DRAIN = true;
+    const float* Xin; float* Xout; bf16* XBout; const float* g; const float* b; float alpha;
+    unsigned long long* xbuf; unsigned* cnt; unsigned want; unsigned* tmo;
+    __device__ __forceinline__ void operator()(const AccT&, const Unit&, int, int, int, int) const {}
+    __device__ __forceinline__ void fused(AccT& acc, const Unit& u, int wr, int wc, int fr_in, int fq_in, LAS unsigned char* lds, int wid, int lane_in) const {
+        int fr = fr_in, fq = fq_in, lane = lane_in; asm volatile("" : "+v"(fr), "+v"(fq), "+v"(lane));
+        LAS f32x2* P = (LAS f32x2*)lds;
+        LAS f32x2* S = (LAS f32x2*)(lds + 8192);
+        const int col0 = u.pn * BM + wc * 32 + 4 * fq;
+#pragma unroll
+        for (int ai = 0; ai < 2; ++ai)
+#pragma unroll
+            for (int m = 0; m < 4; ++m) { const float* rowp = Xin + (size_t)(u.pm * BM + ai * HALF + wr * 64 + m * 16 + fr) * D + col0;
+#pragma unroll
+                for (int bj = 0; bj < 2; ++bj) {
+#pragma unroll
+                    for (int n = 0; n < 2; ++n) acc[ai][bj][m][n] += *(const f32x4*)(rowp + bj * HALF + n * 16) * alpha;
+                    asm volatile("" : "+v"(acc[ai][bj][m][0]), "+v"(acc[ai][bj][m][1]) :: "memory"); } }
+#pragma unroll
+        for (int ai = 0; ai < 2; ++ai)
+#pragma unroll
+            for (int m = 0; m < 4; ++m) {
+                float s = 0.f;
+#pragma unroll
+                for (int bj = 0; bj < 2; ++bj)
+#pragma unroll
+                    for (int n = 0; n < 2; ++n) { const f32x4 x = acc[ai][bj][m][n]; s += (x[0] + x[1]) + (x[2] + x[3]); }
+                s += shfl_lane(s, lane ^ 16); s += shfl_lane(s, lane ^ 32);
+                const float mw = s * (1.0f / 64.0f); float q = 0.f;
+#pragma unroll
+                for (int bj = 0; bj < 2; ++bj)
+#pragma unroll
+                    for (int n = 0; n < 2; ++n) { const f32x4 d = acc[ai][bj][m][n] - mw; q += (d[0] * d[0] + d[1] * d[1]) + (d[2] * d[2] + d[3] * d[3]); }
+                q += shfl_lane(q, lane ^ 16); q += shfl_lane(q, lane ^ 32);
+                if (fq == 0) P[(ai * HALF + wr * 64 + m * 16 + fr) * 4 + wc] = (f32x2){mw, q};
+            }
+        asm volatile("s_waitcnt lgkmcnt(0)" ::: "memory"); __builtin_amdgcn_s_barrier(); asm volatile("" ::: "memory");
+        const int row = wid * 32 + (lane & 31);
+        if (lane < 32) {
+            const f32x2 a = P[row * 4 + 0], bb = P[row * 4 + 1], c = P[row * 4 + 2], d = P[row * 4 + 3];
+            const float mt = (a.x + bb.x + c.x + d.x) * 0.25f;
+            const float da = a.x - mt, db = bb.x - mt, dc = c.x - mt, dd = d.x - mt;
+            const float m2 = (a.y + bb.y) + (c.y + d.y) + 64.0f * ((da * da + db * db) + (dc * dc + dd * dd));
+            unsigned long long* slot = xbuf + ((size_t)(u.pm * BM + row) * 8 + u.pn);
+            __hip_atomic_store(slot, ((unsigned long long)__float_as_uint(m2) << 32) | __float_as_uint(mt), __ATOMIC_RELAXED, __HIP_MEMORY_SCOPE_AGENT);
+        }
+        asm volatile("s_waitcnt vmcnt(0)" ::: "memory");
+        if (lane == 0) __hip_atomic_fetch_add(cnt + 64 * u.pm, 1u, __ATOMIC_RELAXED, __HIP_MEMORY_SCOPE_AGENT);
+        if (wid == 0) {
+            unsigned sp = 0;
+            while ((unsigned)__builtin_amdgcn_readfirstlane(__hip_atomic_load(cnt + 64 * u.pm, __ATOMIC_RELAXED, __HIP_MEMORY_SCOPE_AGENT)) < want) {
+                __builtin_amdgcn_s_sleep(1);
+                if ((++sp & 1023u) == 0u) { if (__builtin_amdgcn_readfirstlane(__hip_atomic_load(tmo, __ATOMIC_RELAXED, __HIP_MEMORY_SCOPE_AGENT)) != 0u) break;
+                    if (sp > (1u << 22)) { if (lane == 0) __hip_atomic_store(tmo, 1u, __ATOMIC_RELAXED, __HIP_MEMORY_SCOPE_AGENT); break; } } }
+            __builtin_amdgcn_fence(__ATOMIC_ACQUIRE, "agent");
+        }
+        asm volatile("s_waitcnt vmcnt(0) lgkmcnt(0)" ::: "memory"); __builtin_amdgcn_s_barrier(); asm volatile("" ::: "memory");
+        if (lane < 32) {
+            const unsigned long long* slot = xbuf + (size_t)(u.pm * BM + row) * 8; float mt[8], m2[8]; float ms = 0.f;
+#pragma unroll
+            for (int t = 0; t < 8; ++t) { const unsigned long long w = __hip_atomic_load(slot + t, __ATOMIC_RELAXED, __HIP_MEMORY_SCOPE_AGENT); mt[t] = __uint_as_float((unsigned)w); m2[t] = __uint_as_float((unsigned)(w >> 32)); ms += mt[t]; }
+            const float mean = ms * 0.125f; float q = 0.f;
+#pragma unroll
+            for (int t = 0; t < 8; ++t) { const float dm = mt[t] - mean; q += m2[t] + 256.0f * dm * dm; }
+            S[row] = (f32x2){mean, rsqrtf(q * (1.0f / 2048.0f) + LN_EPS)};
+        }
+        asm volatile("s_waitcnt lgkmcnt(0)" ::: "memory"); __builtin_amdgcn_s_barrier(); asm volatile("" ::: "memory");
+        asm volatile("" : "+v"(fr), "+v"(fq));
+        const int col5 = u.pn * BM + wc * 32 + 4 * fq;
+#pragma unroll
+        for (int bj = 0; bj < 2; ++bj)
+#pragma unroll
+            for (int n = 0; n < 2; ++n) { const int cc = col5 + bj * HALF + n * 16; const f32x4 gg = *(const f32x4*)(g + cc), bv = *(const f32x4*)(b + cc);
+#pragma unroll
+                for (int ai = 0; ai < 2; ++ai)
+#pragma unroll
+                    for (int m = 0; m < 4; ++m) { const int r = ai * HALF + wr * 64 + m * 16 + fr; const f32x2 sr = S[r]; const size_t off = (size_t)(u.pm * BM + r) * D + cc;
+                        const f32x4 o = (acc[ai][bj][m][n] - sr.x) * sr.y * gg + bv; *(f32x4*)(Xout + off) = o;
+                        u32x2 w; w.x = pk2(o[0], o[1]); w.y = pk2(o[2], o[3]); *(u32x2*)(XBout + off) = w; }
+                asm volatile("" ::: "memory"); }
+    }
+};
 struct EpiRelu2 {
-    static constexpr bool PERM = true;
+    static constexpr bool PERM = true, AFTER_DRAIN = false;
     bf16* O; int ldc;
     __device__ __forceinline__ void operator()(const AccT& acc, const Unit& u, int wr, int wc, int fr_in, int fq_in) const {
         int fr = fr_in, fq = fq_in; asm volatile("" : "+v"(fr), "+v"(fq));
@@ -327,7 +419,7 @@
     }
 };
 struct EpiRgIn {
-    static constexpr bool PERM = true;
+    static constexpr bool PERM = true, AFTER_DRAIN = false;
     bf16* GATE; bf16* URAW;
     __device__ __forceinline__ void operator()(const AccT& acc, const Unit& u, int wr, int wc, int fr_in, int fq_in) const {
         int fr = fr_in, fq = fq_in; asm volatile("" : "+v"(fr), "+v"(fq));
@@ -347,7 +439,7 @@
     }
 };
 struct EpiRgGates {
-    static constexpr bool PERM = true;
+    static constexpr bool PERM = true, AFTER_DRAIN = false;
     const bf16* U; bf16* LA; bf16* INP; const float* ba; const float* bx; const float* spt;
     __device__ __forceinline__ void operator()(const AccT& acc, const Unit& u, int wr, int wc, int fr_in, int fq_in) const {
         int fr = fr_in, fq = fq_in; asm volatile("" : "+v"(fr), "+v"(fq));
@@ -375,7 +467,7 @@
     }
 };
 struct EpiSsdIn {
-    static constexpr bool PERM = true;
+    static constexpr bool PERM = true, AFTER_DRAIN = false;
     bf16* ZS; bf16* XBCR; float* DT; const float* dtb;
     __device__ __forceinline__ void operator()(const AccT& acc, const Unit& u, int wr, int wc, int fr_in, int fq_in) const {
         int fr = fr_in, fq = fq_in; asm volatile("" : "+v"(fr), "+v"(fq));
@@ -407,7 +499,7 @@
     }
 };
 struct EpiQkv {
-    static constexpr bool PERM = true;
+    static constexpr bool PERM = true, AFTER_DRAIN = false;
     bf16* Q; const float* bias;
     __device__ __forceinline__ void operator()(const AccT& acc, const Unit& u, int wr, int wc, int fr_in, int fq_in) const {
         int fr = fr_in, fq = fq_in; asm volatile("" : "+v"(fr), "+v"(fq));
@@ -453,8 +545,10 @@
     const int nblk = N / 32, nitems = (K / 64) * nblk;
     for (int it = F.gw; it < nitems; it += F.ngw) { const int kb = it / nblk, nb = it % nblk; transpose_item(W, N, WT, K, 64 * kb, 32 * nb, 32 * nb, scr, F.lane); }
 }
-__device__ __forceinline__ void p_prologue(const Frame& F0, const float* const* in, bf16* Wb, float* spt) {
+__device__ __forceinline__ void p_prologue(const Frame& F0, const float* const* in, bf16* Wb, float* spt, bf16* XB0) {
     const Frame F = phase_frame(F0);
+    { const int n4 = NGROUP * TG * D / 4, n4p = 2 * TG * D / 4;
+      for (int i = F.gw * 64 + F.lane; i < n4; i += F.ngw * 64) { const f32x4 v = i < n4p ? ((const f32x4*)in[0])[i] : ((const f32x4*)in[1])[i - n4p]; u32x2 w; w.x = pk2(v.x, v.y); w.y = pk2(v.z, v.w); ((u32x2*)XB0)[i] = w; } }
     LAS float* scr = (LAS float*)(F.lds + F.wave * 16384);
     for (int l = 0; l < 2; ++l) {
         conv_matrix(F, in[2] + (size_t)l * 2048 * 4096, 2048, 4096, Wb + W_RGIN + (size_t)l * 4096 * 2048, scr);
@@ -486,13 +580,13 @@
     const int n4 = TG * D / 4;
     for (int i = F.gw * 64 + F.lane; i < n4; i += F.ngw * 64) { const f32x4 v = ((const f32x4*)src)[i]; ((f32x4*)X)[i] = v; u32x2 w; w.x = pk2(v.x, v.y); w.y = pk2(v.z, v.w); ((u32x2*)XB)[i] = w; }
 }
-__device__ __forceinline__ void p_ln(const Frame& F0, float* X, bf16* XB, const float* g, const float* b) {
+__device__ __forceinline__ void p_ln(const Frame& F0, const float* Xi, float* X, bf16* XB, const float* g, const float* b) {
     const Frame F = phase_frame(F0);
     for (int m = F.gw; m < TG; m += F.ngw) {
-        f32x4* xr = (f32x4*)(X + (size_t)m * D) + F.lane;
+        f32x4* xr = (f32x4*)(X + (size_t)m * D) + F.lane; const f32x4* xi = (const f32x4*)(Xi + (size_t)m * D) + F.lane;
         f32x4 v[8]; float s = 0.f;
 #pragma unroll
-        for (int j = 0; j < 8; ++j) { v[j] = xr[64 * j]; s += (v[j].x + v[j].y) + (v[j].z + v[j].w); }
+        for (int j = 0; j < 8; ++j) { v[j] = xi[64 * j]; s += (v[j].x + v[j].y) + (v[j].z + v[j].w); }
         const float mean = wave_sum(s, F.lane) * (1.f / D); float s2 = 0.f;
 #pragma unroll
         for (int j = 0; j < 8; ++j) { v[j] = v[j] - mean; s2 += (v[j].x * v[j].x + v[j].y * v[j].y) + (v[j].z * v[j].z + v[j].w * v[j].w); }
@@ -575,14 +669,19 @@
         *(f32x4*)pr = (f32x4){__expf(ls[0]), __expf(ls[1]), __expf(ls[2]), __expf(ls[3])}; *(f32x4*)(pr + 4) = (f32x4){__expf(ls[4]), __expf(ls[5]), __expf(ls[6]), __expf(ls[7])};
     }
 }
-__device__ __forceinline__ void p_rg_scan_b(const Frame& F0, const float* HEND, const float* PROD, float* HIN, int L) {
+__device__ __forceinline__ void p_rg_scan_b(const Frame& F0, const float* __restrict__ HEND, const float* __restrict__ PROD, float* __restrict__ HIN, int L) {
     const Frame F = phase_frame(F0);
     const int nck = L / 64, nseq = TG / L, total = nseq * 2 * D;
     for (int e = F.gw * 64 + F.lane; e < total; e += F.ngw * 64) {
         const int c = e % D, d = (e / D) & 1, sq = e / (2 * D);
         float h = 0.f;
-        for (int k = 0; k < nck; ++k) { const int ck = sq * nck + (d ? nck - 1 - k : k); const size_t o = ((size_t)ck * 2 + d) * D + c;
-            const float p = PROD[o], he = HEND[o]; HIN[o] = h; h = p * h + he; }
+        for (int k0 = 0; k0 < nck; k0 += 16) {
+            float p[16], he[16];
+#pragma unroll
+            for (int j = 0; j < 16; ++j) { const int k = k0 + j, ck = sq * nck + (d ? nck - 1 - k : k); const size_t o = ((size_t)ck * 2 + d) * D + c; p[j] = PROD[o]; he[j] = HEND[o]; }
+#pragma unroll
+            for (int j = 0; j < 16; ++j) { const int k = k0 + j, ck = sq * nck + (d ? nck - 1 - k : k); const size_t o = ((size_t)ck * 2 + d) * D + c; HIN[o] = h; h = p[j] * h + he[j]; }
+        }
     }
 }
 __device__ __forceinline__ void p_rg_scan_c(const Frame& F0, const bf16* LA, const bf16* INP, const float* HIN, const bf16* GATE, bf16* Y) {
@@ -687,7 +786,7 @@
         __syncthreads();
     }
 }
-__device__ __forceinline__ void p_ssd_rec(const Frame& F0, bf16* ST, const float* DEC, int L) {
+__device__ __forceinline__ void p_ssd_rec(const Frame& F0, bf16* ST, const float* __restrict__ DEC, int L) {
     const Frame F = phase_frame(F0);
     const int nck = L / 128, nseq = TG / L, total = nseq * 131072;
     for (int e = F.gw * 64 + F.lane; e < total; e += F.ngw * 64) {
@@ -695,13 +794,19 @@
         float hst[8];
 #pragma unroll
         for (int j = 0; j < 8; ++j) hst[j] = 0.f;
-#pragma unroll 4
-        for (int k = 0; k < nck; ++k) { const int c = sq * nck + (dir ? nck - 1 - k : k);
-            u32x4* p = (u32x4*)(ST + ((size_t)(c * 2 + dir) * 64 + head) * 8192 + oct * 8);
-            const u32x4 v = *p; const float dec = DEC[(c * 2 + dir) * 64 + head];
-            u32x4 o; o.x = pk2(hst[0], hst[1]); o.y = pk2(hst[2], hst[3]); o.z = pk2(hst[4], hst[5]); o.w = pk2(hst[6], hst[7]); *p = o;
-            hst[0] = hst[0] * dec + bflo(v.x); hst[1] = hst[1] * dec + bfhi(v.x); hst[2] = hst[2] * dec + bflo(v.y); hst[3] = hst[3] * dec + bfhi(v.y);
-            hst[4] = hst[4] * dec + bflo(v.z); hst[5] = hst[5] * dec + bfhi(v.z); hst[6] = hst[6] * dec + bflo(v.w); hst[7] = hst[7] * dec + bfhi(v.w); }
+        for (int k0 = 0; k0 < nck; k0 += 8) {
+            u32x4 v[8]; float dec[8];
+#pragma unroll
+            for (int j = 0; j < 8; ++j) { const int k = k0 + j, c = sq * nck + (dir ? nck - 1 - k : k);
+                v[j] = *(const u32x4*)(ST + ((size_t)(c * 2 + dir) * 64 + head) * 8192 + oct * 8); dec[j] = DEC[(c * 2 + dir) * 64 + head]; }
+#pragma unroll
+            for (int j = 0; j < 8; ++j) { const int k = k0 + j, c = sq * nck + (dir ? nck - 1 - k : k);
+                u32x4 o; o.x = pk2(hst[0], hst[1]); o.y = pk2(hst[2], hst[3]); o.z = pk2(hst[4], hst[5]); o.w = pk2(hst[6], hst[7]);
+                *(u32x4*)(ST + ((size_t)(c * 2 + dir) * 64 + head) * 8192 + oct * 8) = o;
+                const float dc = dec[j]; const u32x4 x = v[j];
+                hst[0] = hst[0] * dc + bflo(x.x); hst[1] = hst[1] * dc + bfhi(x.x); hst[2] = hst[2] * dc + bflo(x.y); hst[3] = hst[3] * dc + bfhi(x.y);
+                hst[4] = hst[4] * dc + bflo(x.z); hst[5] = hst[5] * dc + bfhi(x.z); hst[6] = hst[6] * dc + bflo(x.w); hst[7] = hst[7] * dc + bfhi(x.w); }
+        }
     }
 }
 __device__ __forceinline__ void p_ssd_out(const Frame& F0, const bf16* XT, const bf16* BMt, const bf16* CMt, const float* DT, const float* alog, const float* dskip, const bf16* ST,
@@ -901,6 +1006,12 @@
     XcdBarrier bar; bar.bar = (unsigned*)(ctl + CW_BAR); bar.x = 0; bar.st = nullptr;
     if (ph < 0) bar = xcd_barrier_post((unsigned*)(ctl + CW_BAR), (volatile LAS unsigned*)(F.lds + MISC_OFF) + 8);
 #define RUN(k) (ph < 0 || ph == (k))
+#ifndef PROBE_MASK
+#define PROBE_MASK 0
+#endif
+#define NREP(bit) (((PROBE_MASK >> (bit)) & 1) ? 2 : 1)
+#define REPEAT(bit) _Pragma("unroll 1") for (int rep = 0; rep < NREP(bit); ++rep)
+    float* XDUM = (float*)(ws + WS_SCR + S_DUM); bf16* XBDUM = (bf16*)(ws + WS_SCR + S_DUM + 64 * MiB);
 #define GRID_BAR() do { if (ph < 0) xcd_barrier(bar); } while (0)
 
     bf16* Wb = (bf16*)(ws + WS_W);
@@ -908,53 +1019,56 @@
     bf16* XB = (bf16*)(scr + S_XB); bf16* YB = (bf16*)(scr + S_YB); bf16* HB = (bf16*)(scr + S_HID);
     LAS unsigned char* ring = F.lds;
 
-    if (RUN(0) && args.g_lo == 0 && args.l_lo == 0) { p_prologue(F, args.in, Wb, (float*)(ws + WS_SPT)); GRID_BAR(); }
+    if (RUN(0) && args.g_lo == 0 && args.l_lo == 0) { p_prologue(F, args.in, Wb, (float*)(ws + WS_SPT), (bf16*)(scr + S_XB0)); GRID_BAR(); }
 
     for (int grp = args.g_lo; grp < args.g_hi; ++grp) {
         float* X = args.out + (size_t)grp * TG * D;
         const int L = grp < 2 ? 2048 : 8192;
-        if (RUN(1) && args.l_lo == 0) { const float* src = grp < 2 ? args.in[0] + (size_t)grp * TG * D : args.in[1] + (size_t)(grp - 2) * TG * D; p_copy(F, src, X, XB); GRID_BAR(); }
+        const float* Xin0 = grp < 2 ? args.in[0] + (size_t)grp * TG * D : args.in[1] + (size_t)(grp - 2) * TG * D;
+        const bf16* XB0g = (const bf16*)(scr + S_XB0) + (size_t)grp * TG * D;
         for (int layer = args.l_lo; layer < args.l_hi; ++layer) {
             const int kind = layer % 3, jl = layer / 3;
-            int Kout = 2048; const bf16* Wout;
+            int Kout = 2048; const bf16* Wout; const bf16* XA = layer == 0 ? XB0g : XB;
             if (kind == 0) {
                 bf16* GATE = (bf16*)(scr + S_RG_GATE); bf16* URAW = (bf16*)(scr + S_RG_URAW); bf16* U = (bf16*)(scr + S_RG_U); bf16* LA = (bf16*)(scr + S_RG_LA); bf16* INP = (bf16*)(scr + S_RG_INP);
                 float* HEND = (float*)(scr + S_RG_HEND); float* PROD = (float*)(scr + S_RG_PROD); float* HIN = (float*)(scr + S_RG_HIN);
-                if (RUN(10)) { pg8::Gemm g{XB, Wb + W_RGIN + (size_t)jl * 4096 * 2048, 2048, 2048, 2048, 0}; pg8::StaticOrder S; S.init(TG, 4096, F.G, (int)blockIdx.x);
+                if (RUN(10)) REPEAT(1) { pg8::Gemm g{XA, Wb + W_RGIN + (size_t)jl * 4096 * 2048, 2048, 2048, 2048, 0}; pg8::StaticOrder S; S.init(TG, 4096, F.G, (int)blockIdx.x);
                     pg8::EpiRgIn E{GATE, URAW}; pg8::gemm_phase<pg8::EpiRgIn>(ring, g, S, E); GRID_BAR(); }
-                if (RUN(11)) { p_conv<0>(F, URAW, 2048, L, args.in[3] + (size_t)jl * 4 * 2048, args.in[4] + (size_t)jl * 2048, U, nullptr, nullptr); GRID_BAR(); }
-                if (RUN(12)) { pg8::Gemm g{U, Wb + W_RGGATE + (size_t)jl * 32 * 65536, 2048, 256, 256, 1}; pg8::StaticOrder S; S.init(TG, 32 * 256, F.G, (int)blockIdx.x);
+                if (RUN(11)) REPEAT(3) { p_conv<0>(F, URAW, 2048, L, args.in[3] + (size_t)jl * 4 * 2048, args.in[4] + (size_t)jl * 2048, U, nullptr, nullptr); GRID_BAR(); }
+                if (RUN(12)) REPEAT(1) { pg8::Gemm g{U, Wb + W_RGGATE + (size_t)jl * 32 * 65536, 2048, 256, 256, 1}; pg8::StaticOrder S; S.init(TG, 32 * 256, F.G, (int)blockIdx.x);
                     pg8::EpiRgGates E{U, LA, INP, args.in[6] + (size_t)jl * 2 * 2048, args.in[8] + (size_t)jl * 2 * 2048, (const float*)(ws + WS_SPT) + (size_t)jl * 2 * 2048};
                     pg8::gemm_phase<pg8::EpiRgGates>(ring, g, S, E); GRID_BAR(); }
-                if (RUN(13)) { p_rg_scan_a(F, LA, INP, HEND, PROD); GRID_BAR(); }
-                if (RUN(14)) { p_rg_scan_b(F, HEND, PROD, HIN, L); GRID_BAR(); }
-                if (RUN(15)) { p_rg_scan_c(F, LA, INP, HIN, GATE, YB); GRID_BAR(); }
+                if (RUN(13)) REPEAT(3) { p_rg_scan_a(F, LA, INP, HEND, PROD); GRID_BAR(); }
+                if (RUN(14)) REPEAT(3) { p_rg_scan_b(F, HEND, PROD, HIN, L); GRID_BAR(); }
+                if (RUN(15)) REPEAT(3) { p_rg_scan_c(F, LA, INP, HIN, GATE, YB); GRID_BAR(); }
                 Wout = Wb + W_RGOUT + (size_t)jl * 2048 * 2048;
             } else if (kind == 1) {
                 bf16* ZS = (bf16*)(scr + S_SSD_ZS); bf16* XBCR = (bf16*)(scr + S_SSD_XBCR); bf16* XT = (bf16*)(scr + S_SSD_XT); bf16* BMt = (bf16*)(scr + S_SSD_BM); bf16* CMt = (bf16*)(scr + S_SSD_CM);
                 float* DT = (float*)(scr + S_SSD_DT); float* DEC = (float*)(scr + S_SSD_DEC); bf16* ST = (bf16*)(scr + S_SSD_ST);
-                if (RUN(20)) { pg8::Gemm g{XB, Wb + W_SSDIN, 2048, 2048, 2048, 0}; pg8::StaticOrder S; S.init(TG, SSD_NIN_PAD, F.G, (int)blockIdx.x);
+                if (RUN(20)) REPEAT(1) { pg8::Gemm g{XA, Wb + W_SSDIN, 2048, 2048, 2048, 0}; pg8::StaticOrder S; S.init(TG, SSD_NIN_PAD, F.G, (int)blockIdx.x);
                     pg8::EpiSsdIn E{ZS, XBCR, DT, args.in[14]}; pg8::gemm_phase<pg8::EpiSsdIn>(ring, g, S, E); GRID_BAR(); }
-                if (RUN(21)) { p_conv<1>(F, XBCR, SSD_XBC, L, args.in[12], args.in[13], XT, BMt, CMt); GRID_BAR(); }
-                if (RUN(22)) { p_ssd_states(F, XT, BMt, DT, args.in[15], ST, DEC); GRID_BAR(); }
+                if (RUN(21)) REPEAT(4) { p_conv<1>(F, XBCR, SSD_XBC, L, args.in[12], args.in[13], XT, BMt, CMt); GRID_BAR(); }
+                if (RUN(22)) REPEAT(4) { p_ssd_states(F, XT, BMt, DT, args.in[15], ST, DEC); GRID_BAR(); }
                 if (RUN(23)) { p_ssd_rec(F, ST, DEC, L); GRID_BAR(); }
-                if (RUN(24)) { p_ssd_out(F, XT, BMt, CMt, DT, args.in[15], args.in[16], ST, ZS, args.in[17], YB); GRID_BAR(); }
+                if (RUN(24)) REPEAT(4) { p_ssd_out(F, XT, BMt, CMt, DT, args.in[15], args.in[16], ST, ZS, args.in[17], YB); GRID_BAR(); }
                 Wout = Wb + W_SSDOUT; Kout = 4096;
             } else {
                 bf16* Qb = (bf16*)(scr + S_NA_Q); bf16* Kb = (bf16*)(scr + S_NA_K); bf16* Vb = (bf16*)(scr + S_NA_V);
-                if (RUN(30)) { pg8::Gemm g{XB, Wb + W_NAQKV, 2048, 2048, 2048, 0}; pg8::StaticOrder S; S.init(TG, 6144, F.G, (int)blockIdx.x);
+                if (RUN(30)) REPEAT(1) { pg8::Gemm g{XA, Wb + W_NAQKV, 2048, 2048, 2048, 0}; pg8::StaticOrder S; S.init(TG, 6144, F.G, (int)blockIdx.x);
                     pg8::EpiQkv E{Qb, args.in[20]}; pg8::gemm_phase<pg8::EpiQkv>(ring, g, S, E); GRID_BAR(); }
-                if (RUN(31)) { p_natt(F, Qb, Kb, Vb, args.in[21], YB, L); GRID_BAR(); }
+                if (RUN(31)) REPEAT(5) { p_natt(F, Qb, Kb, Vb, args.in[21], YB, L); GRID_BAR(); }
                 Wout = Wb + W_NAOUT;
             }
+            unsigned long long* xslot = (unsigned long long*)(ws + WS_XSLOT); unsigned* pcnt = (unsigned*)(ctl + CW_SEAM); unsigned* ptmo = (unsigned*)(ctl + CW_TMO);
+            const unsigned ep = (unsigned)((grp * DEPTH + layer) * 2);
             if (RUN(40)) { pg8::Gemm g{YB, Wout, Kout, Kout, Kout, 0}; pg8::StaticOrder S; S.init(TG, D, F.G, (int)blockIdx.x);
-                pg8::EpiResid E{X, D, ALPHA}; pg8::gemm_phase<pg8::EpiResid>(ring, g, S, E); GRID_BAR(); }
-            if (RUN(41)) { p_ln(F, X, XB, args.in[25] + (size_t)layer * D, args.in[26] + (size_t)layer * D); GRID_BAR(); }
-            if (RUN(42)) { pg8::Gemm g{XB, Wb + W_UP + (size_t)layer * 8192 * 2048, 2048, 2048, 2048, 0}; pg8::StaticOrder S; S.init(TG, HID, F.G, (int)blockIdx.x);
+                pg8::EpiResidLn E{layer == 0 ? Xin0 : X, X, XB, args.in[25] + (size_t)layer * D, args.in[26] + (size_t)layer * D, ALPHA, xslot, pcnt, 64u * (ep + 1u), ptmo};
+                pg8::gemm_phase<pg8::EpiResidLn>(ring, g, S, E); GRID_BAR(); }
+            if (RUN(42)) REPEAT(6) { pg8::Gemm g{XB, Wb + W_UP + (size_t)layer * 8192 * 2048, 2048, 2048, 2048, 0}; pg8::StaticOrder S; S.init(TG, HID, F.G, (int)blockIdx.x);
                 pg8::EpiRelu2 E{HB, HID}; pg8::gemm_phase<pg8::EpiRelu2>(ring, g, S, E); GRID_BAR(); }
             if (RUN(43)) { pg8::Gemm g{HB, Wb + W_DOWN + (size_t)layer * 2048 * 8192, 8192, 8192, 8192, 0}; pg8::StaticOrder S; S.init(TG, D, F.G, (int)blockIdx.x);
-                pg8::EpiResid E{X, D, ALPHA}; pg8::gemm_phase<pg8::EpiResid>(ring, g, S, E); GRID_BAR(); }
-            if (RUN(44)) { p_ln(F, X, XB, args.in[27] + (size_t)layer * D, args.in[28] + (size_t)layer * D); GRID_BAR(); }
+                pg8::EpiResidLn E{X, X, XB, args.in[27] + (size_t)layer * D, args.in[28] + (size_t)layer * D, ALPHA, xslot, pcnt, 64u * (ep + 2u), ptmo};
+                pg8::gemm_phase<pg8::EpiResidLn>(ring, g, S, E); GRID_BAR(); }
         }
     }
 #undef RUN
@@ -971,6 +1085,7 @@
         if (hipOccupancyMaxActiveBlocksPerMultiprocessor(&per_cu, (const void*)enc_fwd, NTHR, LDS_BYTES) != hipSuccess || per_cu < 1) { fprintf(stderr, "kernel_launch: occupancy query says %d\n", per_cu); }
         (void)hipGetLastError();
         grid = cus;
+        if (grid != 256) { fprintf(stderr, "kernel_launch: built for 256 CUs (one 256x256 tile per workgroup in the fused LayerNorm phases), got %d\n", cus); grid = -1; return; }
     }
     if (grid < 0) return;
     (void)hipMemsetAsync((char*)d_ws + WS_CTL, 0, CTL_ZERO_BYTES, stream);
@@ -984,13 +1099,12 @@
     auto launch = [&](int g, int l, int ph) { a.g_lo = g; a.g_hi = g + 1; a.l_lo = l; a.l_hi = l + 1; a.ph = ph; hipLaunchKernelGGL(enc_fwd, dim3(grid), dim3(NTHR), LDS_BYTES, stream, a); };
     launch(0, 0, 0);
     for (int g = 0; g < NGROUP; ++g) {
-        launch(g, 0, 1);
         for (int l = 0; l < DEPTH; ++l) {
             const int kind = l % 3;
             if (kind == 0) for (int p = 10; p <= 15; ++p) launch(g, l, p);
             else if (kind == 1) for (int p = 20; p <= 24; ++p) launch(g, l, p);
             else for (int p = 30; p <= 31; ++p) launch(g, l, p);
-            for (int p = 40; p <= 44; ++p) launch(g, l, p);
+            launch(g, l, 40); launch(g, l, 42); launch(g, l, 43);
         }
     }
 #endif
```

Result: faster. 23.87 ms (-3.9%).
